# Kernel optimization log

Hardware: AMD Instinct MI355X
Metric: run time of the kernel (lower is better)

The kernel has to match this reference:

```python
"""Hybrid decoder trunk: DEPTH layers, each = pre-RMSNorm -> two parallel causal token mixers
(gated DeltaNet linear attention and a multi-scale causal pooling mixer) fed by one combined
input projection, merged with per-channel sigmoid gates and one output projection, residual add;
then pre-RMSNorm -> gated MLP with a causal depthwise convolution (ConvGLU style), residual add.
Final RMSNorm.

Input  x: (BATCH, SEQ, D_MODEL) float32
Output y: (BATCH, SEQ, D_MODEL)
"""
import jax, jax.numpy as jnp
from jax import lax
import numpy as np

D_MODEL = 2048
BATCH = 4
SEQ = 4096
DEPTH = 4

N_HEADS = 16
HEAD_DIM = 128
D_LIN = N_HEADS * HEAD_DIM
CONV_QKV = 4
CHUNK = 64
POOL_WINDOWS = (2, 4, 8, 16)
N_POOL_GROUPS = len(POOL_WINDOWS)
D_POOL = D_MODEL
POOL_GROUP_DIM = D_POOL // N_POOL_GROUPS
D_FF = 5632
CONV_FFN = 3
EPS = 1e-6
D_IN_PROJ = 4 * D_LIN + 2 * N_HEADS + D_POOL + 2 * D_MODEL


def rmsnorm(x, w):
    xf = x.astype(jnp.float32)
    y = xf * lax.rsqrt(jnp.mean(xf * xf, axis=-1, keepdims=True) + EPS)
    return (y * w.astype(jnp.float32)).astype(x.dtype)


def l2norm(x):
    xf = x.astype(jnp.float32)
    return xf * lax.rsqrt(jnp.sum(xf * xf, axis=-1, keepdims=True) + EPS)


def causal_dwconv(x, w):
    width = w.shape[0]
    seq = x.shape[1]
    xp = jnp.pad(x, ((0, 0), (width - 1, 0), (0, 0)))
    y = xp[:, 0:seq] * w[0]
    for j in range(1, width):
        y = y + xp[:, j:j + seq] * w[j]
    return y


def gated_delta_rule(q, k, v, g, beta):
    """Chunked gated delta rule.
    q, k: (B, S, H, Dk) (l2-normalised, q pre-scaled); v: (B, S, H, Dv); g: (B, S, H) log-decay;
    beta: (B, S, H). Recurrence: S_t = a_t S_{t-1} + beta_t k_t (v_t - a_t S_{t-1}^T k_t)^T,
    o_t = S_t^T q_t with a_t = exp(g_t). Returns (B, S, H, Dv) float32."""
    f32 = jnp.float32
    q, k, v, g, beta = (t.astype(f32) for t in (q, k, v, g, beta))
    bsz, seq, nh, dk = q.shape
    dv = v.shape[-1]
    pad = (-seq) % CHUNK
    if pad:
        q, k, v = (jnp.pad(t, ((0, 0), (0, pad), (0, 0), (0, 0))) for t in (q, k, v))
        g, beta = (jnp.pad(t, ((0, 0), (0, pad), (0, 0))) for t in (g, beta))
    n_chunks = (seq + pad) // CHUNK

    def to_chunks(t):
        return t.reshape(bsz, n_chunks, CHUNK, nh, t.shape[-1]).transpose(0, 3, 1, 2, 4)

    q, k, v = to_chunks(q), to_chunks(k), to_chunks(v)
    g = g.reshape(bsz, n_chunks, CHUNK, nh).transpose(0, 3, 1, 2)
    beta = beta.reshape(bsz, n_chunks, CHUNK, nh).transpose(0, 3, 1, 2)
    g = jnp.cumsum(g, axis=-1)

    tril = jnp.tril(jnp.ones((CHUNK, CHUNK), dtype=bool))
    strict = jnp.tril(jnp.ones((CHUNK, CHUNK), dtype=bool), k=-1)
    diff = g[..., :, None] - g[..., None, :]
    decay = jnp.exp(jnp.where(tril, diff, -jnp.inf))

    k_beta = k * beta[..., None]
    v_beta = v * beta[..., None]
    lmat = jnp.where(strict, jnp.einsum('bhnid,bhnjd->bhnij', k_beta, k) * decay, 0.0)
    amat = lmat + jnp.eye(CHUNK, dtype=f32)
    rhs = jnp.concatenate([v_beta, k_beta * jnp.exp(g)[..., None]], axis=-1)
    sol = lax.linalg.triangular_solve(amat, rhs, left_side=True, lower=True, unit_diagonal=True)
    u_val = sol[..., :dv]
    w_cum = sol[..., dv:]

    attn_intra = jnp.einsum('bhnid,bhnjd->bhnij', q, k) * decay
    q_decay = q * jnp.exp(g)[..., None]
    k_to_end = k * jnp.exp(g[..., -1:] - g)[..., None]
    chunk_decay = jnp.exp(g[..., -1])

    xs = tuple(jnp.moveaxis(t, 2, 0) for t in (u_val, w_cum, q_decay, attn_intra, k_to_end, chunk_decay))

    def step(state, inp):
        u_c, w_c, qd_c, at_c, ke_c, dec_c = inp
        v_new = u_c - jnp.einsum('bhcd,bhdv->bhcv', w_c, state)
        o_c = jnp.einsum('bhcd,bhdv->bhcv', qd_c, state) + jnp.einsum('bhij,bhjv->bhiv', at_c, v_new)
        state = state * dec_c[..., None, None] + jnp.einsum('bhcd,bhcv->bhdv', ke_c, v_new)
        return state, o_c

    state0 = jnp.zeros((bsz, nh, dk, dv), dtype=f32)
    _, o = lax.scan(step, state0, xs)
    o = o.transpose(1, 0, 3, 2, 4).reshape(bsz, n_chunks * CHUNK, nh, dv)
    return o[:, :seq]


def causal_multiscale_pool(u):
    """u: (B, S, G, Cg). Group g: trailing mean over the last POOL_WINDOWS[g] positions
    (fewer at the sequence start, padding excluded) minus the token itself. Cumulative-sum form."""
    seq = u.shape[1]
    uf = u.astype(jnp.float32)
    cs = jnp.pad(jnp.cumsum(uf, axis=1), ((0, 0), (1, 0), (0, 0), (0, 0)))
    t = jnp.arange(seq)
    outs = []
    for gi, win in enumerate(POOL_WINDOWS):
        hi = cs[:, 1:, gi]
        lo = cs[:, jnp.maximum(t + 1 - win, 0), gi]
        cnt = jnp.minimum(t + 1, win).astype(jnp.float32)
        outs.append((hi - lo) / cnt[None, :, None])
    pooled = jnp.stack(outs, axis=2)
    return (pooled - uf).astype(u.dtype)


def setup_inputs(seed: int = 0) -> dict:
    key = jax.random.key(seed)
    ks = jax.random.split(key, 20)
    f32 = jnp.float32

    def nrm(k, shape, scale):
        return jax.random.normal(k, shape, f32) * scale

    def gain(k, shape):
        return 1.0 + 0.02 * jax.random.normal(k, shape, f32)

    x = jax.random.normal(ks[0], (BATCH, SEQ, D_MODEL), f32)
    a_init = jax.random.uniform(ks[4], (DEPTH, N_HEADS), f32, 1.0, 16.0)
    dt = jnp.exp(jax.random.uniform(ks[5], (DEPTH, N_HEADS), f32, np.log(1e-3), np.log(1e-1)))
    dt_bias = dt + jnp.log(-jnp.expm1(-dt))
    return {
        "x": x,
        "norm_mix_w": gain(ks[1], (DEPTH, D_MODEL)),
        "w_in": nrm(ks[2], (DEPTH, D_MODEL, D_IN_PROJ), D_MODEL ** -0.5),
        "conv_qkv_w": nrm(ks[3], (DEPTH, CONV_QKV, 3 * D_LIN), CONV_QKV ** -0.5),
        "a_log": jnp.log(a_init),
        "dt_bias": dt_bias,
        "gdn_norm_w": gain(ks[6], (DEPTH, HEAD_DIM)),
        "pool_w": nrm(ks[7], (DEPTH, N_POOL_GROUPS, POOL_GROUP_DIM, POOL_GROUP_DIM), POOL_GROUP_DIM ** -0.5),
        "pool_scale": gain(ks[8], (DEPTH, D_POOL)),
        "w_out": nrm(ks[9], (DEPTH, D_MODEL, D_MODEL), D_MODEL ** -0.5),
        "norm_ffn_w": gain(ks[10], (DEPTH, D_MODEL)),
        "w_up": nrm(ks[11], (DEPTH, D_MODEL, 2 * D_FF), D_MODEL ** -0.5),
        "conv_ffn_w": nrm(ks[12], (DEPTH, CONV_FFN, D_FF), CONV_FFN ** -0.5),
        "conv_ffn_b": nrm(ks[13], (DEPTH, D_FF), 0.02),
        "w_down": nrm(ks[14], (DEPTH, D_FF, D_MODEL), D_FF ** -0.5),
        "norm_final_w": gain(ks[15], (D_MODEL,)),
    }


def reference(x, norm_mix_w, w_in, conv_qkv_w, a_log, dt_bias, gdn_norm_w, pool_w, pool_scale,
              w_out, norm_ffn_w, w_up, conv_ffn_w, conv_ffn_b, w_down, norm_final_w):
    bsz, seq, _ = x.shape
    splits = np.cumsum([D_LIN, D_LIN, D_LIN, D_LIN, N_HEADS, N_HEADS, D_POOL, D_MODEL]).tolist()
    for l in range(DEPTH):
        h = rmsnorm(x, norm_mix_w[l])
        proj = jnp.einsum('bsd,de->bse', h, w_in[l])
        q, k, v, z, b_raw, a_raw, p_in, g_a, g_b = jnp.split(proj, splits, axis=-1)

        qkv = jax.nn.silu(causal_dwconv(jnp.concatenate([q, k, v], axis=-1), conv_qkv_w[l]))
        q, k, v = jnp.split(qkv, 3, axis=-1)
        q = l2norm(q.reshape(bsz, seq, N_HEADS, HEAD_DIM)) * (HEAD_DIM ** -0.5)
        k = l2norm(k.reshape(bsz, seq, N_HEADS, HEAD_DIM))
        v = v.reshape(bsz, seq, N_HEADS, HEAD_DIM)
        beta = jax.nn.sigmoid(b_raw.astype(jnp.float32))
        g_log = -jnp.exp(a_log[l].astype(jnp.float32)) * jax.nn.softplus(
            a_raw.astype(jnp.float32) + dt_bias[l].astype(jnp.float32))
        o = gated_delta_rule(q, k, v, g_log, beta).astype(x.dtype)
        o = rmsnorm(o, gdn_norm_w[l]) * jax.nn.silu(z.reshape(bsz, seq, N_HEADS, HEAD_DIM))
        y_a = o.reshape(bsz, seq, D_LIN)

        pooled = causal_multiscale_pool(p_in.reshape(bsz, seq, N_POOL_GROUPS, POOL_GROUP_DIM))
        y_b = jnp.einsum('bsgc,gcd->bsgd', pooled, pool_w[l]).reshape(bsz, seq, D_POOL) * pool_scale[l]

        mixed = jax.nn.sigmoid(g_a) * y_a + jax.nn.sigmoid(g_b) * y_b
        x = x + jnp.einsum('bsd,de->bse', mixed, w_out[l])

        h = rmsnorm(x, norm_ffn_w[l])
        gate, up = jnp.split(jnp.einsum('bsd,df->bsf', h, w_up[l]), 2, axis=-1)
        gate = causal_dwconv(gate, conv_ffn_w[l]) + conv_ffn_b[l]
        x = x + jnp.einsum('bsf,fd->bsd', jax.nn.gelu(gate, approximate=False) * up, w_down[l])
    return rmsnorm(x, norm_final_w)
```

## Files before the change

### kernel.hip

```cpp
#include <hip/hip_runtime.h>
#include <cstdio>
#include <cstdint>

namespace pg8 {
#define PG8_LAS __attribute__((address_space(3)))
typedef unsigned short bf16_t;
typedef short bf16x8 __attribute__((ext_vector_type(8)));
typedef float f32x4 __attribute__((ext_vector_type(4)));
typedef unsigned u32x4 __attribute__((ext_vector_type(4)));
constexpr int BM = 256, BK = 64, HALF = 128, HTB = HALF * BK * 2  , STAGE_BYTES = 8 * HTB, NXCD = 8, WGM = 8;

__host__ __device__ __forceinline__ int lds_byte(int r, int c) { const int st = (r >> 4) * 2 + (c >> 5), rr = r & 15, cc = c & 31, ob = rr * 64 + cc * 2; return st * 1024 + (ob ^ (((ob >> 9) & 1) << 5)); }
__host__ __device__ __forceinline__ void stage_rc(int b, int& R, int& C) { const int st = b / 1024, sb = b % 1024, swz = sb ^ (((sb >> 9) & 1) << 5); R = (st >> 1) * 16 + swz / 64; C = (st & 1) * 32 + (swz % 64) / 2; }
__host__ __device__ __forceinline__ int perm32(int rho) { const int n = rho >> 4, i = rho & 15; return 8 * (i >> 2) + 4 * n + (i & 3); }

struct Unit { int pm, pn; };
struct Gemm { const bf16_t* A; const bf16_t* Bt; int M, N, K, lda, ldb, agrp; };

struct StaticOrder {
    int nM, nN, nwg, G, c;
    __host__ __device__ void init(int M, int N, int G_, int c_) { nM = M / BM; nN = N / BM; nwg = nM * nN; G = G_; c = c_; }
    __host__ __device__ bool next(int i, Unit& u) const {
        const long L = (long)i * G + c; if (L >= nwg) return false;
        int wgid = (int)L; { const int q = nwg / NXCD, r = nwg % NXCD, xcd = wgid % NXCD, off = wgid / NXCD; wgid = (xcd < r ? xcd * (q + 1) : r * (q + 1) + (xcd - r) * q) + off; }
        const int nig = WGM * nN, gid = wgid / nig, fm = gid * WGM, gsz = (nM - fm) < WGM ? (nM - fm) : WGM;
        u.pm = fm + ((wgid % nig) % gsz); u.pn = (wgid % nig) / gsz; return true;
    }
    __device__ __forceinline__ void a_ready(const Unit&) const {}
    __device__ __forceinline__ void done(const Unit&) const {}
};

__device__ __forceinline__ unsigned cvt_pk_bf16(float lo, float hi) { unsigned r; asm volatile("v_cvt_pk_bf16_f32 %0, %1, %2" : "=v"(r) : "v"(lo), "v"(hi)); return r; }
typedef float f32x2 __attribute__((ext_vector_type(2)));

struct EpiBf16 {
    static constexpr bool PERM = true, AFTER_DRAIN = false;
    bf16_t* O; int ldc;
    __device__ __forceinline__ void operator()(const f32x4 (&acc)[2][2][4][2], const Unit& u, int wr, int wc, int fr, int fq) const {
        const int row0 = u.pm * BM + wr * 64 + fr; const int col0 = u.pn * BM + wc * 32 + 8 * fq;
#pragma unroll
        for (int ai = 0; ai < 2; ++ai)
#pragma unroll
            for (int m = 0; m < 4; ++m) { bf16_t* rowp = O + (size_t)(row0 + ai * HALF + m * 16) * ldc + col0;
#pragma unroll
                for (int bj = 0; bj < 2; ++bj) { const f32x4 v0 = acc[ai][bj][m][0], v1 = acc[ai][bj][m][1];
                    u32x4 w; w.x = cvt_pk_bf16(v0[0], v0[1]); w.y = cvt_pk_bf16(v0[2], v0[3]); w.z = cvt_pk_bf16(v1[0], v1[1]); w.w = cvt_pk_bf16(v1[2], v1[3]);
                    *(u32x4*)(rowp + bj * HALF) = w; } }
    }
};
struct EpiResF32 {
    static constexpr bool PERM = false, AFTER_DRAIN = false;
    const float* base; float* out; int ldc;
    __device__ __forceinline__ void operator()(const f32x4 (&acc)[2][2][4][2], const Unit& u, int wr, int wc, int fr, int fq) const {
        const int row0 = u.pm * BM + wr * 64 + fr, col0 = u.pn * BM + wc * 32 + 4 * fq;
#pragma unroll
        for (int ai = 0; ai < 2; ++ai)
#pragma unroll
            for (int m = 0; m < 4; ++m) { const size_t off = (size_t)(row0 + ai * HALF + m * 16) * ldc + col0;
                f32x4 bs[2][2];
#pragma unroll
                for (int bj = 0; bj < 2; ++bj)
#pragma unroll
                    for (int n = 0; n < 2; ++n) bs[bj][n] = *(const f32x4*)(base + off + bj * HALF + n * 16);
#pragma unroll
                for (int bj = 0; bj < 2; ++bj)
#pragma unroll
                    for (int n = 0; n < 2; ++n) *(f32x4*)(out + off + bj * HALF + n * 16) = bs[bj][n] + acc[ai][bj][m][n];
                asm volatile("" ::: "memory"); }
    }
};

__device__ __forceinline__ f32x2 gelu_pk(f32x2 v) {
    const f32x2 av = __builtin_elementwise_abs(v), d = av * 0.2316418882f + 1.0f;
    f32x2 t; t.x = __builtin_amdgcn_rcpf(d.x); t.y = __builtin_amdgcn_rcpf(d.y);
    f32x2 q = t * 0.5307027145f + (-0.7265760135f); q = q * t + 0.7107068705f; q = q * t + (-0.142248368f); q = q * t + 0.127414796f; q = q * t;
    const f32x2 s = (v * v) * (-0.72134752044f);
    f32x2 e; e.x = __builtin_amdgcn_exp2f(s.x); e.y = __builtin_amdgcn_exp2f(s.y);
    const f32x2 m = v * (q * e), r = v - m;
    f32x2 o; o.x = v.x < 0.f ? m.x : r.x; o.y = v.y < 0.f ? m.y : r.y; return o;
}
template <int N> __device__ __forceinline__ float row_ror(float x) { return __builtin_bit_cast(float, __builtin_amdgcn_update_dpp(0, __builtin_bit_cast(int, x), 0x120 + N, 0xf, 0xf, false)); }
struct EpiGlu {
    static constexpr bool PERM = true, AFTER_DRAIN = false;
    bf16_t* ACT; const float* cw; const float* cb; float* edge; PG8_LAS float* xb; int dff;
    __device__ __forceinline__ void operator()(const f32x4 (&acc)[2][2][4][2], const Unit& u, int wr, int wc, int fr, int fq) const {
        const int f0 = u.pn * 128 + wc * 32 + 8 * fq;
        if (fr >= 14) {
#pragma unroll
            for (int ai = 0; ai < 2; ++ai) { PG8_LAS f32x4* p = (PG8_LAS f32x4*)(xb + ((((wr * 2 + ai) * 4 + wc) * 2 + (fr - 14)) * 32 + 8 * fq)); p[0] = acc[ai][0][3][0]; p[1] = acc[ai][0][3][1]; }
        }
        asm volatile("s_waitcnt lgkmcnt(0)" ::: "memory"); __builtin_amdgcn_s_barrier(); asm volatile("" ::: "memory");
        f32x4 w0[2], w1[2], w2[2], bb[2];
#pragma unroll
        for (int n = 0; n < 2; ++n) { w0[n] = *(const f32x4*)(cw + f0 + 4 * n); w1[n] = *(const f32x4*)(cw + dff + f0 + 4 * n); w2[n] = *(const f32x4*)(cw + 2 * dff + f0 + 4 * n); bb[n] = *(const f32x4*)(cb + f0 + 4 * n); }
        const bool seq_start = (u.pm & 15) == 0;
#pragma unroll
        for (int ai = 0; ai < 2; ++ai) {
            f32x4 pr1[2], pr2[2];
            if (wr == 1 || ai == 1) { const int swr = (wr == 1) ? 0 : 1, sai = (wr == 1) ? ai : 0; const PG8_LAS f32x4* p = (const PG8_LAS f32x4*)(xb + ((((swr * 2 + sai) * 4 + wc) * 2) * 32 + 8 * fq));
                const f32x4 a0 = p[0], a1 = p[1], b0 = p[8], b1 = p[9]; pr1[0] = b0; pr1[1] = b1; pr2[0] = (fr == 0) ? a0 : b0; pr2[1] = (fr == 0) ? a1 : b1; }
            else { pr1[0] = pr1[1] = pr2[0] = pr2[1] = (f32x4){0.f, 0.f, 0.f, 0.f}; }
            const bool defer_blk = (ai == 0) && (wr == 0) && !seq_start;
#pragma unroll
            for (int m = 0; m < 4; ++m) {
                const int row = u.pm * BM + ai * HALF + wr * 64 + m * 16 + fr; u32x4 w;
#pragma unroll
                for (int n = 0; n < 2; ++n) { const f32x4 g = acc[ai][0][m][n], up = acc[ai][1][m][n]; f32x4 r1, r2, a;
                    r1[0] = row_ror<1>(g[0]); r1[1] = row_ror<1>(g[1]); r1[2] = row_ror<1>(g[2]); r1[3] = row_ror<1>(g[3]);
                    r2[0] = row_ror<2>(g[0]); r2[1] = row_ror<2>(g[1]); r2[2] = row_ror<2>(g[2]); r2[3] = row_ror<2>(g[3]);
#pragma unroll
                    for (int e = 0; e < 4; ++e) { const float p1 = (fr >= 1) ? r1[e] : pr1[n][e], p2 = (fr >= 2) ? r2[e] : pr2[n][e]; a[e] = w0[n][e] * p2 + w1[n][e] * p1 + w2[n][e] * g[e] + bb[n][e]; }
                    pr1[n] = r1; pr2[n] = r2;
                    const f32x2 x0 = gelu_pk((f32x2){a[0], a[1]}), x1 = gelu_pk((f32x2){a[2], a[3]});
                    const unsigned lo = cvt_pk_bf16(x0.x * up[0], x0.y * up[1]), hi = cvt_pk_bf16(x1.x * up[2], x1.y * up[3]);
                    if (n == 0) { w.x = lo; w.y = hi; } else { w.z = lo; w.w = hi; } }
                if (defer_blk && m == 0 && fr < 2) { float* eg = edge + ((size_t)((1 * 64 + u.pm) * 2 + fr)) * dff + f0; float* eu = edge + ((size_t)((2 * 64 + u.pm) * 2 + fr)) * dff + f0;
                    *(f32x4*)eg = acc[0][0][0][0]; *(f32x4*)(eg + 4) = acc[0][0][0][1]; *(f32x4*)eu = acc[0][1][0][0]; *(f32x4*)(eu + 4) = acc[0][1][0][1]; }
                else *(u32x4*)(ACT + (size_t)row * dff + f0) = w;
                if (ai == 1 && wr == 1 && m == 3 && fr >= 14) { float* el = edge + ((size_t)((0 * 64 + u.pm) * 2 + (fr - 14))) * dff + f0; *(f32x4*)el = acc[1][0][3][0]; *(f32x4*)(el + 4) = acc[1][0][3][1]; }
            }
        }
    }
};

template <class Epi, class Sched, bool ALIGN_EPI = false, bool SP2 = false>
__device__ __forceinline__ void gemm_phase(PG8_LAS unsigned char* lds, const Gemm g, const Sched& S, const Epi& E) {
    int tid_ = threadIdx.x; asm volatile("" : "+v"(tid_));
    const int tid = tid_, wid = __builtin_amdgcn_readfirstlane(tid >> 6), lane = tid & 63, wr = wid >> 2, wc = wid & 3, fr = lane & 15, fq = lane >> 4;
    const int K = g.K, nt = K / BK;
    unsigned voffA[2], voffB[2];
#pragma unroll
    for (int i = 0; i < 2; ++i) { int R, C; stage_rc(tid * 16 + i * 8192, R, C); const int Rb = Epi::PERM ? ((R & ~31) + perm32(R & 31)) : R;
        voffA[i] = (unsigned)(R * g.lda + C) * 2u; voffB[i] = (unsigned)(Rb * g.ldb + C) * 2u; }
    const size_t kstep = (size_t)(BK * 2);
    const size_t hsA = (size_t)HALF * g.lda * 2, hsB = (size_t)HALF * g.ldb * 2;
    const size_t tsA = 2 * hsA, tsB = 2 * hsB;
#define PG8_UA(u) ((const char*)g.A + (size_t)(u).pm * tsA + (g.agrp ? (size_t)((u).pn / g.agrp) * (size_t)K * 2 : (size_t)0))
#define PG8_UB(u) ((const char*)g.Bt + (size_t)(u).pn * tsB)
    const unsigned ldsw = (unsigned)wid * 1024u;
    const int aoff = lds_byte(wr * 64 + fr, fq * 8), boff = lds_byte(wc * 32 + fr, fq * 8);
#define PG8_SA(b, h) (((b) * 2 + (h)) * HTB)
#define PG8_SB(b, h) ((4 + (b) * 2 + (h)) * HTB)
#define PG8_STAGE(bufoff, gbase, voff) do { _Pragma("unroll") for (int _i = 0; _i < 2; ++_i) \
        __builtin_amdgcn_global_load_lds((const unsigned*)((const char*)(gbase) + (voff)[_i]), (PG8_LAS unsigned*)(lds + (bufoff) + ldsw + _i * 8192), 16, 0, 0); } while (0)
#define PG8_LDA(dst, b, h) do { _Pragma("unroll") for (int m = 0; m < 4; ++m) _Pragma("unroll") for (int k = 0; k < 2; ++k) dst[m][k] = *(const PG8_LAS bf16x8*)(lds + PG8_SA(b, h) + aoff + m * 2048 + k * 1024); } while (0)
#define PG8_LDB(dst, b, h) do { _Pragma("unroll") for (int n = 0; n < 2; ++n) _Pragma("unroll") for (int k = 0; k < 2; ++k) dst[n][k] = *(const PG8_LAS bf16x8*)(lds + PG8_SB(b, h) + boff + n * 2048 + k * 1024); } while (0)
#define PG8_MMA(ai, bj, At, Bt) do { __builtin_amdgcn_s_setprio(1); _Pragma("unroll") for (int m = 0; m < 4; ++m) _Pragma("unroll") for (int n = 0; n < 2; ++n) _Pragma("unroll") for (int k = 0; k < 2; ++k) \
        acc[ai][bj][m][n] = __builtin_amdgcn_mfma_f32_16x16x32_bf16(Bt[n][k], At[m][k], acc[ai][bj][m][n], 0, 0, 0); __builtin_amdgcn_s_setprio(0); } while (0)
#define PG8_WAIT_V(n) asm volatile("s_waitcnt vmcnt(" #n ")" ::: "memory")
#define PG8_WAIT_L(n) asm volatile("s_waitcnt lgkmcnt(" #n ")" ::: "memory")
#define PG8_BAR __builtin_amdgcn_s_barrier()
#define PG8_SCHED __builtin_amdgcn_sched_barrier(0)
    Unit cur, nxt; int ui = 0;
    if (!S.next(0, cur)) return;
    f32x4 acc[2][2][4][2];
#pragma unroll
    for (int a = 0; a < 2; ++a)
#pragma unroll
        for (int b = 0; b < 2; ++b)
#pragma unroll
            for (int m = 0; m < 4; ++m)
#pragma unroll
                for (int n = 0; n < 2; ++n) acc[a][b][m][n] = (f32x4){0.f, 0.f, 0.f, 0.f};
    bf16x8 At[4][2], B0[2][2], B1[2][2];
    const char* cA = PG8_UA(cur); const char* cB = PG8_UB(cur);
    S.a_ready(cur);
    if constexpr (SP2) {
        PG8_STAGE(PG8_SB(0, 0), cB, voffB); PG8_STAGE(PG8_SB(0, 1), cB + hsB, voffB); PG8_STAGE(PG8_SA(0, 0), cA, voffA); PG8_STAGE(PG8_SA(0, 1), cA + hsA, voffA);
        if (wr == 1) PG8_BAR;
        PG8_WAIT_V(2); PG8_BAR;
        PG8_STAGE(PG8_SB(1, 0), cB + kstep, voffB); PG8_STAGE(PG8_SA(1, 0), cA + kstep, voffA); PG8_STAGE(PG8_SB(1, 1), cB + hsB + kstep, voffB);
        PG8_WAIT_V(6); PG8_BAR;
    } else {
        PG8_STAGE(PG8_SB(0, 0), cB, voffB); PG8_STAGE(PG8_SA(0, 0), cA, voffA); PG8_STAGE(PG8_SB(0, 1), cB + hsB, voffB); PG8_STAGE(PG8_SA(0, 1), cA + hsA, voffA);
        if (wr == 1) PG8_BAR;
        PG8_WAIT_V(4); PG8_BAR;
        PG8_STAGE(PG8_SB(1, 0), cB + kstep, voffB); PG8_STAGE(PG8_SA(1, 0), cA + kstep, voffA); PG8_STAGE(PG8_SB(1, 1), cB + hsB + kstep, voffB);
        PG8_WAIT_V(6); PG8_BAR;
    }
    for (;;) {
        const bool has_next = S.next(ui + 1, nxt);
        const char* nA = has_next ? PG8_UA(nxt) : cA; const char* nB = has_next ? PG8_UB(nxt) : cB;
        for (int t = 0; t < nt; t += 2) {
            const bool last = (t == nt - 2);
            const char* a1 = cA + (size_t)(t + 1) * kstep;
            const char* a2 = last ? nA : cA + (size_t)(t + 2) * kstep; const char* b2 = last ? nB : cB + (size_t)(t + 2) * kstep;
            const char* a3 = a2 + kstep; const char* b3 = b2 + kstep;
            if (last && has_next) S.a_ready(nxt);
            if constexpr (SP2) {
            PG8_LDB(B0, 0, 0); PG8_LDB(B1, 0, 1); PG8_SCHED; PG8_LDA(At, 0, 0); PG8_STAGE(PG8_SA(1, 1), a1 + hsA, voffA);
            PG8_WAIT_V(8); PG8_WAIT_L(0); PG8_BAR; PG8_MMA(0, 0, At, B0); PG8_MMA(0, 1, At, B1); PG8_BAR; PG8_SCHED;
            PG8_LDA(At, 0, 1); PG8_STAGE(PG8_SB(0, 0), b2, voffB); PG8_STAGE(PG8_SB(0, 1), b2 + hsB, voffB); PG8_STAGE(PG8_SA(0, 0), a2, voffA);
            PG8_WAIT_V(8); PG8_WAIT_L(0); PG8_BAR; PG8_MMA(1, 0, At, B0); PG8_MMA(1, 1, At, B1); PG8_BAR; PG8_SCHED;
            PG8_LDB(B0, 1, 0); PG8_LDB(B1, 1, 1); PG8_SCHED; PG8_LDA(At, 1, 0); PG8_STAGE(PG8_SA(0, 1), a2 + hsA, voffA);
            PG8_WAIT_V(8); PG8_WAIT_L(0); PG8_BAR; PG8_MMA(0, 0, At, B0); PG8_MMA(0, 1, At, B1); PG8_BAR; PG8_SCHED;
            PG8_LDA(At, 1, 1); PG8_STAGE(PG8_SB(1, 0), b3, voffB); PG8_STAGE(PG8_SB(1, 1), b3 + hsB, voffB); PG8_STAGE(PG8_SA(1, 0), a3, voffA);
            PG8_WAIT_V(8); PG8_WAIT_L(0); PG8_BAR; PG8_MMA(1, 0, At, B0); PG8_MMA(1, 1, At, B1); PG8_BAR; PG8_SCHED;
            } else {
            PG8_LDB(B0, 0, 0); PG8_SCHED; PG8_LDA(At, 0, 0); PG8_STAGE(PG8_SA(1, 1), a1 + hsA, voffA);
            PG8_WAIT_L(8); PG8_BAR; PG8_WAIT_L(0); PG8_MMA(0, 0, At, B0); PG8_BAR; PG8_SCHED;
            PG8_LDB(B1, 0, 1); PG8_STAGE(PG8_SB(0, 0), b2, voffB);
            PG8_BAR; PG8_WAIT_L(0); PG8_MMA(0, 1, At, B1); PG8_BAR;
            PG8_LDA(At, 0, 1); PG8_STAGE(PG8_SA(0, 0), a2, voffA);
            PG8_BAR; PG8_WAIT_L(0); PG8_MMA(1, 0, At, B0); PG8_BAR; PG8_SCHED;
            PG8_STAGE(PG8_SB(0, 1), b2 + hsB, voffB);
            PG8_WAIT_V(6); PG8_BAR; PG8_MMA(1, 1, At, B1); PG8_BAR;
            PG8_LDB(B0, 1, 0); PG8_SCHED; PG8_LDA(At, 1, 0); PG8_STAGE(PG8_SA(0, 1), a2 + hsA, voffA);
            PG8_WAIT_L(8); PG8_BAR; PG8_WAIT_L(0); PG8_MMA(0, 0, At, B0); PG8_BAR; PG8_SCHED;
            PG8_LDB(B1, 1, 1); PG8_STAGE(PG8_SB(1, 0), b3, voffB);
            PG8_BAR; PG8_WAIT_L(0); PG8_MMA(0, 1, At, B1); PG8_BAR;
            PG8_LDA(At, 1, 1); PG8_STAGE(PG8_SA(1, 0), a3, voffA);
            PG8_BAR; PG8_WAIT_L(0); PG8_MMA(1, 0, At, B0); PG8_BAR; PG8_SCHED;
            PG8_STAGE(PG8_SB(1, 1), b3 + hsB, voffB);
            PG8_WAIT_V(6); PG8_BAR; PG8_MMA(1, 1, At, B1); PG8_BAR;
            }
        }
        if constexpr (ALIGN_EPI) { if (wr == 0) PG8_BAR; }
        if constexpr (!Epi::AFTER_DRAIN) { E(acc, cur, wr, wc, fr, fq); S.done(cur); }
        if (!has_next) break;
#pragma unroll
        for (int a = 0; a < 2; ++a)
#pragma unroll
            for (int b = 0; b < 2; ++b)
#pragma unroll
                for (int m = 0; m < 4; ++m)
#pragma unroll
                    for (int n = 0; n < 2; ++n) acc[a][b][m][n] = (f32x4){0.f, 0.f, 0.f, 0.f};
        cur = nxt; cA = nA; cB = nB; ++ui;
        if constexpr (ALIGN_EPI) { if (wr == 1) PG8_BAR; }
    }
    PG8_WAIT_V(0);
    if constexpr (!ALIGN_EPI) { if (wr == 0) PG8_BAR; }
    PG8_BAR;
    if constexpr (Epi::AFTER_DRAIN) { E.fused(acc, cur, wr, wc, fr, fq, lds, wid, lane); S.done(cur); }
#undef PG8_UA
#undef PG8_UB
#undef PG8_SA
#undef PG8_SB
#undef PG8_STAGE
#undef PG8_LDA
#undef PG8_LDB
#undef PG8_MMA
#undef PG8_WAIT_V
#undef PG8_WAIT_L
#undef PG8_BAR
#undef PG8_SCHED
}
}

typedef unsigned short bf16;
typedef short bf16x8 __attribute__((ext_vector_type(8)));
typedef float f32x4 __attribute__((ext_vector_type(4)));
typedef unsigned v4u __attribute__((ext_vector_type(4)));
typedef unsigned v2u __attribute__((ext_vector_type(2)));
typedef float f32x2_t __attribute__((ext_vector_type(2)));
#define LAS __attribute__((address_space(3)))
#define DI __device__ __forceinline__
constexpr int D = 2048, BATCH = 4, SEQ = 4096, DEPTH = 4, NH = 16, HD = 128, DFF = 5632;
constexpr int M = BATCH * SEQ;
constexpr int NPROJ = 14336;
constexpr int NIN = 14368;
constexpr int C_Q = 0, C_K = 2048, C_V = 4096, C_Z = 6144, C_P = 8192, C_GA = 10240, C_GB = 12288;
constexpr float EPS = 1e-6f;
constexpr int NWAVES = 8, NTHREADS = 512;

constexpr size_t MiB = 1u << 20;
constexpr size_t WS_CTL = 0;
constexpr size_t WS_WIN = 1 * MiB;
constexpr size_t WS_WOUT = 226 * MiB;
constexpr size_t WS_WUP = 258 * MiB;
constexpr size_t WS_WDN = 434 * MiB;
constexpr size_t WS_WPL = 522 * MiB;
constexpr size_t WS_H = 530 * MiB;
constexpr size_t WS_BA = 594 * MiB;
constexpr size_t WS_BETA = 596 * MiB;
constexpr size_t WS_G = 597 * MiB;
constexpr size_t WS_PROJ = 598 * MiB;
constexpr size_t WS_BIG2 = 1046 * MiB;
constexpr size_t WS_O = 1430 * MiB;
constexpr size_t WS_POOLED = 1558 * MiB;
constexpr size_t WS_YB = 1622 * MiB;
constexpr size_t WS_MIXED = 1686 * MiB;
constexpr size_t WS_EDGE = 1750 * MiB;
constexpr size_t WS_END = 1760 * MiB;
static_assert(WS_WIN + (size_t)4 * NIN * D * 2 <= WS_WOUT && WS_WUP + (size_t)4 * 2 * DFF * D * 2 <= WS_WDN && WS_WDN + (size_t)4 * D * DFF * 2 <= WS_WPL, "ws map");
static_assert(WS_PROJ + (size_t)M * NPROJ * 2 <= WS_BIG2 && WS_BIG2 + (size_t)3 * M * D * 4 <= WS_O, "ws map");

struct Ctx { const float* in[16]; float* out; unsigned char* ws; };
typedef LAS const unsigned long long* PTab;
DI unsigned long long tab_ld(PTab T, int i) { const unsigned long long v = T[i]; const unsigned lo = __builtin_amdgcn_readfirstlane((unsigned)v), hi = __builtin_amdgcn_readfirstlane((unsigned)(v >> 32)); return ((unsigned long long)hi << 32) | lo; }
#define GAS __attribute__((address_space(1)))
DI const float* inp(PTab T, int i) { return (const float*)(const GAS float*)tab_ld(T, i); }
DI float* outp(PTab T) { return (float*)(GAS float*)tab_ld(T, 16); }
DI unsigned char* wsp(PTab T) { return (unsigned char*)(GAS unsigned char*)tab_ld(T, 17); }
enum { I_X = 0, I_NMW, I_WIN, I_CQW, I_ALOG, I_DTB, I_GNW, I_PW, I_PS, I_WOUT, I_NFW, I_WUP, I_CFW, I_CFB, I_WDN, I_NFIN };

DI int otid() { int t = threadIdx.x; asm volatile("" : "+v"(t)); return t; }
DI float bf2f(bf16 b) { return __uint_as_float(((unsigned)b) << 16); }
DI unsigned f2bf(float f) { unsigned u = __float_as_uint(f); return (u + 0x7fffu + ((u >> 16) & 1u)) >> 16; }
DI unsigned pk2(float lo, float hi) { return f2bf(lo) | (f2bf(hi) << 16); }
DI float lo16(unsigned w) { return __uint_as_float(w << 16); }
DI float hi16(unsigned w) { return __uint_as_float(w & 0xffff0000u); }
DI float wave_sum(float v) {
#pragma unroll
    for (int o = 1; o < 64; o <<= 1) v += __shfl_xor(v, o);
    return v;
}
DI float sigmoidf_(float x) { return 1.0f / (1.0f + expf(-x)); }
DI float siluf_(float x) { return x / (1.0f + expf(-x)); }
DI float softplusf_(float x) { return fmaxf(x, 0.f) + log1pf(expf(-fabsf(x))); }
DI float fexp(float x) { return __builtin_amdgcn_exp2f(x * 1.4426950408889634f); }
DI float frcp(float x) { return __builtin_amdgcn_rcpf(x); }
DI float frsq(float x) { return __builtin_amdgcn_rsqf(x); }
DI float fsigmoid(float x) { return frcp(1.0f + fexp(-x)); }
DI float fsilu(float x) { return x * frcp(1.0f + fexp(-x)); }
DI float gelu_erf(float x) { return 0.5f * x * (1.0f + erff(x * 0.70710678118654752f)); }

DI void transpose_item(const float* W, int ldw, int src_col0, int k0, bf16* WT, int K, int dst_row0, LAS float* scr, int lane) {
#pragma unroll 8
    for (int i = 0; i < 32; ++i) { const int kk = 2 * i + (lane >> 5); scr[kk * 33 + (lane & 31)] = W[(size_t)(k0 + kk) * ldw + src_col0 + (lane & 31)]; }
    asm volatile("s_waitcnt lgkmcnt(0)" ::: "memory");
    const int c = lane & 7;
#pragma unroll
    for (int j = 0; j < 4; ++j) { const int n = (lane >> 3) + 8 * j; const LAS float* s = scr + (8 * c) * 33 + n;
        v4u o; o.x = pk2(s[0 * 33], s[1 * 33]); o.y = pk2(s[2 * 33], s[3 * 33]); o.z = pk2(s[4 * 33], s[5 * 33]); o.w = pk2(s[6 * 33], s[7 * 33]);
        *(v4u*)(WT + (size_t)(dst_row0 + n) * K + k0 + 8 * c) = o; }
    asm volatile("s_waitcnt lgkmcnt(0)" ::: "memory");
}
constexpr int IT_IN = (D / 64) * (NIN / 32), IT_OUT = (D / 64) * (D / 32), IT_UP = (D / 64) * (2 * DFF / 32), IT_DN = (DFF / 64) * (D / 32), IT_PL = 4 * (512 / 64) * (512 / 32);
constexpr int IT_LAYER = IT_IN + IT_OUT + IT_UP + IT_DN + IT_PL;
DI void ph_convert(PTab T, LAS unsigned char* lds) {
    const int tid = otid(), lane = tid & 63, wave = __builtin_amdgcn_readfirstlane(tid >> 6), gw = blockIdx.x * NWAVES + wave, ngw = gridDim.x * NWAVES; (void)lane; (void)gw; (void)ngw;
    unsigned char* const ws = wsp(T); (void)ws;
    LAS float* scr = (LAS float*)(lds + wave * 16384);
    for (int it = gw; it < DEPTH * IT_LAYER; it += ngw) {
        const int l = it / IT_LAYER; int r = it % IT_LAYER;
        if (r < IT_IN) { const int nblk = NIN / 32, kb = r / nblk, nb = r % nblk; const int n0 = 32 * nb;
            const int sc = n0 < 8192 ? n0 : (n0 < NPROJ ? n0 + 32 : 8192 + (n0 - NPROJ));
            transpose_item(inp(T, I_WIN) + (size_t)l * D * NIN, NIN, sc, 64 * kb, (bf16*)(ws + WS_WIN) + (size_t)l * NIN * D, D, n0, scr, lane); continue; }
        r -= IT_IN;
        if (r < IT_OUT) { const int nblk = D / 32, kb = r / nblk, nb = r % nblk;
            transpose_item(inp(T, I_WOUT) + (size_t)l * D * D, D, 32 * nb, 64 * kb, (bf16*)(ws + WS_WOUT) + (size_t)l * D * D, D, 32 * nb, scr, lane); continue; }
        r -= IT_OUT;
        if (r < IT_UP) { const int nblk = 2 * DFF / 32, kb = r / nblk, nb = r % nblk;
            const int n0 = 32 * nb, sc = ((n0 >> 7) & 1) * DFF + 128 * (n0 >> 8) + (n0 & 127);
            transpose_item(inp(T, I_WUP) + (size_t)l * D * 2 * DFF, 2 * DFF, sc, 64 * kb, (bf16*)(ws + WS_WUP) + (size_t)l * 2 * DFF * D, D, n0, scr, lane); continue; }
        r -= IT_UP;
        if (r < IT_DN) { const int nblk = D / 32, kb = r / nblk, nb = r % nblk;
            transpose_item(inp(T, I_WDN) + (size_t)l * DFF * D, D, 32 * nb, 64 * kb, (bf16*)(ws + WS_WDN) + (size_t)l * D * DFF, DFF, 32 * nb, scr, lane); continue; }
        r -= IT_DN;
        { const int g = r / 128, rr = r % 128, kb = rr / 16, nb = rr % 16;
            transpose_item(inp(T, I_PW) + (size_t)(l * 4 + g) * 512 * 512, 512, 32 * nb, 64 * kb, (bf16*)(ws + WS_WPL) + (size_t)l * D * 512, 512, g * 512 + 32 * nb, scr, lane); }
    }
}

DI void ph_rmsnorm_bf16(const float* x, const float* w, bf16* out) {
    const int tid = otid(), lane = tid & 63, wave = __builtin_amdgcn_readfirstlane(tid >> 6), gw = blockIdx.x * NWAVES + wave, ngw = gridDim.x * NWAVES;
    for (int m = gw; m < M; m += ngw) {
        const f32x4* xr = (const f32x4*)(x + (size_t)m * D) + lane; f32x4 v[8]; float s = 0.f;
#pragma unroll
        for (int j = 0; j < 8; ++j) { v[j] = xr[64 * j]; s += (v[j].x * v[j].x + v[j].y * v[j].y) + (v[j].z * v[j].z + v[j].w * v[j].w); }
        const float rstd = 1.0f / sqrtf(wave_sum(s) * (1.0f / D) + EPS);
        v2u* o = (v2u*)(out + (size_t)m * D) + lane;
#pragma unroll
        for (int j = 0; j < 8; ++j) { const f32x4 ww = ((const f32x4*)w)[lane + 64 * j]; v2u p; p.x = pk2(v[j].x * rstd * ww.x, v[j].y * rstd * ww.y); p.y = pk2(v[j].z * rstd * ww.z, v[j].w * rstd * ww.w); o[64 * j] = p; }
    }
}
DI void ph_rmsnorm_f32(const float* x, const float* w, float* out) {
    const int tid = otid(), lane = tid & 63, wave = __builtin_amdgcn_readfirstlane(tid >> 6), gw = blockIdx.x * NWAVES + wave, ngw = gridDim.x * NWAVES;
    for (int m = gw; m < M; m += ngw) {
        const f32x4* xr = (const f32x4*)(x + (size_t)m * D) + lane; f32x4 v[8]; float s = 0.f;
#pragma unroll
        for (int j = 0; j < 8; ++j) { v[j] = xr[64 * j]; s += (v[j].x * v[j].x + v[j].y * v[j].y) + (v[j].z * v[j].z + v[j].w * v[j].w); }
        const float rstd = 1.0f / sqrtf(wave_sum(s) * (1.0f / D) + EPS);
        f32x4* o = (f32x4*)(out + (size_t)m * D) + lane;
#pragma unroll
        for (int j = 0; j < 8; ++j) { const f32x4 ww = ((const f32x4*)w)[lane + 64 * j]; o[64 * j] = (f32x4){v[j].x * rstd * ww.x, v[j].y * rstd * ww.y, v[j].z * rstd * ww.z, v[j].w * rstd * ww.w}; }
    }
}

DI void ph_ba(PTab T, int l) {
    const int tid = otid(), lane = tid & 63, wave = __builtin_amdgcn_readfirstlane(tid >> 6), gw = blockIdx.x * NWAVES + wave, ngw = gridDim.x * NWAVES; (void)lane; (void)gw; (void)ngw;
    unsigned char* const ws = wsp(T); (void)ws;
    const bf16* H = (const bf16*)(ws + WS_H); const bf16* Wt = (const bf16*)(ws + WS_WIN) + ((size_t)l * NIN + NPROJ) * D; float* BA = (float*)(ws + WS_BA);
    const int r = lane & 15, g = lane >> 4;
    for (int wt = gw; wt < M / 16; wt += ngw) {
        const bf16* ap = H + (size_t)(wt * 16 + r) * D + 8 * g; const bf16* b0p = Wt + (size_t)r * D + 8 * g; const bf16* b1p = Wt + (size_t)(16 + r) * D + 8 * g;
        f32x4 acc0 = {0.f, 0.f, 0.f, 0.f}, acc1 = {0.f, 0.f, 0.f, 0.f};
#pragma unroll 4
        for (int k0 = 0; k0 < D; k0 += 32) { const bf16x8 a = *(const bf16x8*)(ap + k0), b0 = *(const bf16x8*)(b0p + k0), b1 = *(const bf16x8*)(b1p + k0);
            acc0 = __builtin_amdgcn_mfma_f32_16x16x32_bf16(a, b0, acc0, 0, 0, 0); acc1 = __builtin_amdgcn_mfma_f32_16x16x32_bf16(a, b1, acc1, 0, 0, 0); }
#pragma unroll
        for (int j = 0; j < 4; ++j) { float* o = BA + (size_t)(wt * 16 + 4 * g + j) * 32; o[r] = acc0[j]; o[16 + r] = acc1[j]; }
    }
}

DI void ph_qkvconv_naive(PTab T, int l) {
    const int tid = otid(), lane = tid & 63, wave = __builtin_amdgcn_readfirstlane(tid >> 6), gw = blockIdx.x * NWAVES + wave, ngw = gridDim.x * NWAVES; (void)lane; (void)gw; (void)ngw;
    unsigned char* const ws = wsp(T); (void)ws;
    const bf16* P = (const bf16*)(ws + WS_PROJ); const float* cw = inp(T, I_CQW) + (size_t)l * 4 * 3 * D;
    float* QN = (float*)(ws + WS_BIG2); float* KN = QN + (size_t)M * D; float* VN = KN + (size_t)M * D;
    for (int task = gw; task < M * NH; task += ngw) {
        const int m = task >> 4, hh = task & 15, t = m & (SEQ - 1);
#pragma unroll
        for (int sec = 0; sec < 3; ++sec) {
            const int col = sec * D + hh * HD + 2 * lane; float a0 = 0.f, a1 = 0.f;
#pragma unroll
            for (int j = 0; j < 4; ++j) { const int tt = t - 3 + j; if (tt >= 0) { const unsigned w = *(const unsigned*)(P + (size_t)(m - 3 + j) * NPROJ + col);
                    a0 += cw[(size_t)j * 3 * D + col] * lo16(w); a1 += cw[(size_t)j * 3 * D + col + 1] * hi16(w); } }
            a0 = siluf_(a0); a1 = siluf_(a1);
            float* dst = (sec == 0 ? QN : sec == 1 ? KN : VN) + (size_t)m * D + hh * HD + 2 * lane;
            if (sec < 2) { const float ss = wave_sum(a0 * a0 + a1 * a1); float sc = 1.0f / sqrtf(ss + EPS); if (sec == 0) sc *= 0.08838834764831845f; a0 *= sc; a1 *= sc; }
            dst[0] = a0; dst[1] = a1;
        }
        if (lane == 0) { const float* ba = (const float*)(ws + WS_BA) + (size_t)m * 32;
            ((float*)(ws + WS_BETA))[(size_t)m * 16 + hh] = sigmoidf_(ba[hh]);
            ((float*)(ws + WS_G))[(size_t)m * 16 + hh] = -expf(inp(T, I_ALOG)[l * NH + hh]) * softplusf_(ba[16 + hh] + inp(T, I_DTB)[l * NH + hh]); }
    }
}
DI void ph_gdn_naive(PTab T, LAS unsigned char* lds) {
    const int tid = otid(), unit0 = blockIdx.x, nunits_stride = gridDim.x;
    unsigned char* const ws = wsp(T);
    const float* QN = (const float*)(ws + WS_BIG2); const float* KN = QN + (size_t)M * D; const float* VN = KN + (size_t)M * D;
    const float* BETA = (const float*)(ws + WS_BETA); const float* G = (const float*)(ws + WS_G); float* O = (float*)(ws + WS_O);
    constexpr int TB = 16;
    LAS float* kl = (LAS float*)lds;
    LAS float* ql = kl + TB * 144;
    LAS float* vl = ql + TB * 144;
    LAS float* bl = vl + TB * 128;
    const int j = tid >> 2, p = tid & 3;
    for (int u = unit0; u < BATCH * NH; u += nunits_stride) {
        const int b = u >> 4, hh = u & 15; float S[32];
#pragma unroll
        for (int i = 0; i < 32; ++i) S[i] = 0.f;
        for (int t0 = 0; t0 < SEQ; t0 += TB) {
            __syncthreads();
            for (int e = tid; e < TB * 128; e += NTHREADS) { const int tt = e >> 7, cc = e & 127; const size_t gi = (size_t)(b * SEQ + t0 + tt) * D + hh * HD + cc;
                kl[tt * 144 + (cc >> 5) * 36 + (cc & 31)] = KN[gi]; ql[tt * 144 + (cc >> 5) * 36 + (cc & 31)] = QN[gi]; vl[tt * 128 + cc] = VN[gi]; }
            if (tid < TB) { const size_t gi = (size_t)(b * SEQ + t0 + tid) * 16 + hh; bl[tid * 2] = BETA[gi]; bl[tid * 2 + 1] = expf(G[gi]); }
            __syncthreads();
            for (int tt = 0; tt < TB; ++tt) {
                const float beta = bl[tt * 2], a = bl[tt * 2 + 1]; const LAS float* kp = kl + tt * 144 + p * 36; const LAS float* qp = ql + tt * 144 + p * 36;
                float kk[32]; float d = 0.f;
#pragma unroll
                for (int i = 0; i < 32; ++i) { kk[i] = kp[i]; d += S[i] * kk[i]; }
                d += __shfl_xor(d, 1); d += __shfl_xor(d, 2);
                const float vn = beta * (vl[tt * 128 + j] - a * d); float oo = 0.f;
#pragma unroll
                for (int i = 0; i < 32; ++i) { S[i] = a * S[i] + kk[i] * vn; oo += S[i] * qp[i]; }
                oo += __shfl_xor(oo, 1); oo += __shfl_xor(oo, 2);
                if (p == 0) O[(size_t)(b * SEQ + t0 + tt) * D + hh * HD + j] = oo;
            }
        }
    }
}
template <int WIN> DI void pooled_run(const bf16* P, bf16* PO, int m0, int col) {
    float r0[WIN], r1[WIN], s0 = 0.f, s1 = 0.f; const int t0 = m0 & (SEQ - 1);
#pragma unroll
    for (int j = 0; j < WIN; ++j) { const unsigned w = (t0 - WIN + j >= 0) ? *(const unsigned*)(P + (size_t)(m0 - WIN + j) * NPROJ + col) : 0u; r0[j] = lo16(w); r1[j] = hi16(w); s0 += r0[j]; s1 += r1[j]; }
    for (int base = 0; base < 128; base += WIN) {
        unsigned w[WIN];
#pragma unroll
        for (int j = 0; j < WIN; ++j) w[j] = *(const unsigned*)(P + (size_t)(m0 + base + j) * NPROJ + col);
#pragma unroll
        for (int j = 0; j < WIN; ++j) { const float x0 = lo16(w[j]), x1 = hi16(w[j]); s0 += x0 - r0[j]; s1 += x1 - r1[j]; r0[j] = x0; r1[j] = x1;
            const int t = t0 + base + j; const float inv = frcp((float)((t + 1) < WIN ? (t + 1) : WIN));
            *(unsigned*)(PO + (size_t)(m0 + base + j) * D + col) = pk2(s0 * inv - x0, s1 * inv - x1); }
    }
}
DI void ph_pooled(PTab T) {
    unsigned char* const ws = wsp(T); const bf16* P = (const bf16*)(ws + WS_PROJ) + C_P; bf16* PO = (bf16*)(ws + WS_POOLED);
    const int tid = otid();
    for (int e = blockIdx.x * NTHREADS + tid; e < (M / 128) * (D / 2); e += gridDim.x * NTHREADS) {
        const int c2 = e & 1023, rb = e >> 10, col = 2 * c2, gi = c2 >> 8, m0 = rb * 128;
        if (gi == 0) pooled_run<2>(P, PO, m0, col); else if (gi == 1) pooled_run<4>(P, PO, m0, col); else if (gi == 2) pooled_run<8>(P, PO, m0, col); else pooled_run<16>(P, PO, m0, col);
    }
}
DI void ph_mix(PTab T, int l) {
    const int tid = otid(); unsigned char* const ws = wsp(T);
    const bf16* P = (const bf16*)(ws + WS_PROJ); const bf16* Y = (const bf16*)(ws + WS_O); const float* SSO = (const float*)(ws + WS_G); const bf16* YB = (const bf16*)(ws + WS_YB); bf16* MX = (bf16*)(ws + WS_MIXED);
    const float* gnw = inp(T, I_GNW) + l * HD; const float* ps = inp(T, I_PS) + l * D;
    for (int e = blockIdx.x * NTHREADS + tid; e < M * (D / 8); e += gridDim.x * NTHREADS) {
        const int m = e >> 8, cb = e & 255, col = 8 * cb, hh = cb >> 4;
        const v4u o = *(const v4u*)(Y + (size_t)m * D + col), z = *(const v4u*)(P + (size_t)m * NPROJ + C_Z + col), ga = *(const v4u*)(P + (size_t)m * NPROJ + C_GA + col),
                  gb = *(const v4u*)(P + (size_t)m * NPROJ + C_GB + col), yb = *(const v4u*)(YB + (size_t)m * D + col);
        const float rstd = frsq(SSO[(size_t)m * 16 + hh] * (1.0f / HD) + EPS);
        const f32x4 g0 = *(const f32x4*)(gnw + (col & 127)), g1 = *(const f32x4*)(gnw + (col & 127) + 4), s0 = *(const f32x4*)(ps + col), s1 = *(const f32x4*)(ps + col + 4);
        v4u r;
#pragma unroll
        for (int i = 0; i < 4; ++i) { const float gl = (i < 2) ? g0[2 * i] : g1[2 * i - 4], gh = (i < 2) ? g0[2 * i + 1] : g1[2 * i - 3], sl = (i < 2) ? s0[2 * i] : s1[2 * i - 4], sh = (i < 2) ? s0[2 * i + 1] : s1[2 * i - 3];
            const float a = fsigmoid(lo16(ga[i])) * (lo16(o[i]) * rstd * gl * fsilu(lo16(z[i]))) + fsigmoid(lo16(gb[i])) * lo16(yb[i]) * sl;
            const float c = fsigmoid(hi16(ga[i])) * (hi16(o[i]) * rstd * gh * fsilu(hi16(z[i]))) + fsigmoid(hi16(gb[i])) * hi16(yb[i]) * sh;
            r[i] = pk2(a, c); }
        *(v4u*)(MX + (size_t)m * D + col) = r;
    }
}
DI void ph_glu_fix(PTab T, int l) {
    unsigned char* const ws = wsp(T); const float* edge = (const float*)(ws + WS_EDGE); bf16* ACT = (bf16*)(ws + WS_BIG2);
    const float* cw = inp(T, I_CFW) + (size_t)l * 3 * DFF; const float* cb = inp(T, I_CFB) + (size_t)l * DFF;
    const int tid = otid();
    for (int e = blockIdx.x * NTHREADS + tid; e < 64 * DFF; e += gridDim.x * NTHREADS) {
        const int pm = e / DFF, f = e % DFF; if ((pm & 15) == 0) continue;
        const float gm2 = edge[((size_t)((0 * 64 + pm - 1) * 2 + 0)) * DFF + f], gm1 = edge[((size_t)((0 * 64 + pm - 1) * 2 + 1)) * DFF + f];
        const float g0 = edge[((size_t)((1 * 64 + pm) * 2 + 0)) * DFF + f], g1 = edge[((size_t)((1 * 64 + pm) * 2 + 1)) * DFF + f];
        const float u0 = edge[((size_t)((2 * 64 + pm) * 2 + 0)) * DFF + f], u1 = edge[((size_t)((2 * 64 + pm) * 2 + 1)) * DFF + f];
        const float w0 = cw[f], w1 = cw[DFF + f], w2 = cw[2 * DFF + f], bb = cb[f];
        ACT[(size_t)(pm * 256) * DFF + f] = (bf16)f2bf(gelu_erf(w0 * gm2 + w1 * gm1 + w2 * g0 + bb) * u0);
        ACT[(size_t)(pm * 256 + 1) * DFF + f] = (bf16)f2bf(gelu_erf(w0 * gm1 + w1 * g0 + w2 * g1 + bb) * u1);
    }
}
typedef float f32x16 __attribute__((ext_vector_type(16)));
typedef __bf16 bf16x2_t __attribute__((ext_vector_type(2)));
DI unsigned cvtpk(float lo, float hi) { const f32x2_t v = {lo, hi}; const bf16x2_t b = __builtin_convertvector(v, bf16x2_t); return __builtin_bit_cast(unsigned, b); }
DI bf16x8 mk8(float a0, float a1, float a2, float a3, float a4, float a5, float a6, float a7) { v4u p; p.x = cvtpk(a0, a1); p.y = cvtpk(a2, a3); p.z = cvtpk(a4, a5); p.w = cvtpk(a6, a7); return __builtin_bit_cast(bf16x8, p); }
#define MFMA32(a, b, c) __builtin_amdgcn_mfma_f32_32x32x16_bf16((a), (b), (c), 0, 0, 0)
#define PACK_STEP(x, s) mk8((x)[8 * (s)], (x)[8 * (s) + 1], (x)[8 * (s) + 2], (x)[8 * (s) + 3], (x)[8 * (s) + 4], (x)[8 * (s) + 5], (x)[8 * (s) + 6], (x)[8 * (s) + 7])
DI f32x16 zero16() { f32x16 z; for (int i = 0; i < 16; ++i) z[i] = 0.f; return z; }
DI bf16x8 frag_row(const LAS float* p) { const f32x4 a = *(const LAS f32x4*)p, b = *(const LAS f32x4*)(p + 4); return mk8(a.x, a.y, a.z, a.w, b.x, b.y, b.z, b.w); }
DI bf16x8 frag_row_s(const LAS float* p, const LAS float* f) { const f32x4 a = *(const LAS f32x4*)p, b = *(const LAS f32x4*)(p + 4), fa = *(const LAS f32x4*)f, fb = *(const LAS f32x4*)(f + 4);
    return mk8(a.x * fa.x, a.y * fa.y, a.z * fa.z, a.w * fa.w, b.x * fb.x, b.y * fb.y, b.z * fb.z, b.w * fb.w); }
DI bf16x8 frag_col(const LAS float* p, int stride) { return mk8(p[0], p[stride], p[2 * stride], p[3 * stride], p[4 * stride], p[5 * stride], p[6 * stride], p[7 * stride]); }

constexpr int OFF_WT = 0, OFF_QDT = 16384, OFF_KE = 32768, OFF_ATT = 49152, OFF_U = 55296, MAIN_BYTES = 49152, ATT_BYTES = 6144, UNIT_BYTES = 71680;
constexpr int NUNITS = BATCH * NH * (SEQ / 64);
static_assert((size_t)NUNITS * UNIT_BYTES <= 384 * MiB, "gdn image fits its region");
constexpr int QS = 132, LS = 68;
constexpr int L_QN = 0, L_KN = 64 * QS * 4, L_VN = 2 * 64 * QS * 4, L_LM = 3 * 64 * QS * 4, L_TM = L_LM + 64 * LS * 4, L_VEC = L_TM + 64 * LS * 4;
static_assert(L_VEC + 5 * 256 <= 161792, "chunk-local LDS map");

#define LDS_BAR() do { asm volatile("s_waitcnt lgkmcnt(0)" ::: "memory"); __builtin_amdgcn_s_barrier(); asm volatile("" ::: "memory"); } while (0)
struct ChunkIn { unsigned raw[3][11]; float b_raw, a_raw; };
DI void gdn_chunk_load(PTab T, int unit, ChunkIn& in, int lane, int w) {
    unsigned char* const ws = wsp(T);
    const int bh = unit >> 6, n = unit & 63, b = bh >> 4, hh = bh & 15, m0 = b * SEQ + n * 64;
    const bf16* P = (const bf16*)(ws + WS_PROJ) + (size_t)hh * HD + 2 * lane;
#pragma unroll
    for (int sec = 0; sec < 3; ++sec)
#pragma unroll
        for (int i = 0; i < 11; ++i) { const int rr = 8 * w - 3 + i; in.raw[sec][i] = (n * 64 + rr >= 0) ? *(const unsigned*)(P + (size_t)(m0 + rr) * NPROJ + sec * D) : 0u; }
    if (w == 0) { const float* ba = (const float*)(ws + WS_BA) + (size_t)(m0 + lane) * 32; in.b_raw = ba[hh]; in.a_raw = ba[16 + hh]; } else { in.b_raw = 0.f; in.a_raw = 0.f; }
}
DI void gdn_chunk_unit(PTab T, int l, LAS unsigned char* lds, int unit, int next_unit, ChunkIn& in) {
    const int tid = otid(), lane = tid & 63, w = __builtin_amdgcn_readfirstlane(tid >> 6), c = lane & 31, h = lane >> 5;
    unsigned char* const ws = wsp(T);
    const int bh = unit >> 6, hh = bh & 15;
    LAS float* QN = (LAS float*)(lds + L_QN); LAS float* KN = (LAS float*)(lds + L_KN); LAS float* VN = (LAS float*)(lds + L_VN);
    LAS float* LM = (LAS float*)(lds + L_LM); LAS float* TM = (LAS float*)(lds + L_TM);
    LAS float* VG = (LAS float*)(lds + L_VEC); LAS float* VBETA = VG + 64; LAS float* VEG = VG + 128; LAS float* VEKE = VG + 192; LAS float* VBEG = VG + 256;
    unsigned char* const ub = ws + WS_BIG2 + (size_t)unit * UNIT_BYTES;
    {
        const float* cw = inp(T, I_CQW) + (size_t)l * 4 * 3 * D + hh * HD + 2 * lane;
#pragma unroll
        for (int sec = 0; sec < 3; ++sec) {
            float w0[4], w1[4];
#pragma unroll
            for (int j = 0; j < 4; ++j) { w0[j] = cw[(size_t)j * 3 * D + sec * D]; w1[j] = cw[(size_t)j * 3 * D + sec * D + 1]; }
            LAS float* dst = (sec == 0 ? QN : sec == 1 ? KN : VN) + 2 * lane;
#pragma unroll
            for (int r = 0; r < 8; ++r) {
                float a0 = 0.f, a1 = 0.f;
#pragma unroll
                for (int j = 0; j < 4; ++j) { a0 += w0[j] * lo16(in.raw[sec][r + j]); a1 += w1[j] * hi16(in.raw[sec][r + j]); }
                a0 = fsilu(a0); a1 = fsilu(a1);
                if (sec < 2) { const float ss = wave_sum(a0 * a0 + a1 * a1); float sc = frsq(ss + EPS); if (sec == 0) sc *= 0.08838834764831845f; a0 *= sc; a1 *= sc; }
                *(LAS f32x2_t*)(dst + (8 * w + r) * QS) = (f32x2_t){a0, a1};
            }
        }
        if (w == 0) {
            const float beta = sigmoidf_(in.b_raw); const float g = -expf(inp(T, I_ALOG)[l * NH + hh]) * softplusf_(in.a_raw + inp(T, I_DTB)[l * NH + hh]);
            float G = g;
#pragma unroll
            for (int o = 1; o < 64; o <<= 1) { const float t = __shfl_up(G, o); if (lane >= o) G += t; }
            const float G63 = __shfl(G, 63); const float eg = expf(G);
            VG[lane] = G; VBETA[lane] = beta; VEG[lane] = eg; VEKE[lane] = expf(G63 - G); VBEG[lane] = beta * eg;
            if (lane == 63) ((float*)(ws + WS_BETA))[unit] = eg;
        }
        if (next_unit >= 0) gdn_chunk_load(T, next_unit, in, lane, w);
    }
    LDS_BAR();
    if (w < 3) {
        const int ti = (w == 0) ? 0 : 1, tj = (w == 2) ? 1 : 0;
        f32x16 acc = zero16();
#pragma unroll
        for (int ks = 0; ks < 8; ++ks) acc = MFMA32(frag_row(KN + (32 * ti + c) * QS + 16 * ks + 8 * h), frag_row(KN + (32 * tj + c) * QS + 16 * ks + 8 * h), acc);
        const int jp = 32 * tj + c; const float Gj = VG[jp];
#pragma unroll
        for (int g4 = 0; g4 < 4; ++g4) { const int ip0 = 32 * ti + 8 * g4 + 4 * h; const f32x4 Gi = *(const LAS f32x4*)(VG + ip0), Bi = *(const LAS f32x4*)(VBETA + ip0);
#pragma unroll
            for (int q = 0; q < 4; ++q) { const int ip = ip0 + q; LM[ip * LS + jp] = (ip > jp) ? Bi[q] * acc[4 * g4 + q] * fexp(Gi[q] - Gj) : 0.f; } }
    }
    LDS_BAR();
    if (w == 0) {
        const int blk = h; const LAS float* Lp = LM + (32 * blk) * LS + 32 * blk; float t[32];
#pragma unroll
        for (int ii = 0; ii < 32; ++ii) {
            float a = (c == ii) ? 1.f : 0.f;
#pragma unroll
            for (int j4 = 0; j4 < (ii + 3) / 4; ++j4) { const f32x4 lv = *(const LAS f32x4*)(Lp + ii * LS + 4 * j4);
#pragma unroll
                for (int q = 0; q < 4; ++q) if (4 * j4 + q < ii) a -= lv[q] * t[4 * j4 + q]; }
            t[ii] = a;
        }
#pragma unroll
        for (int ii = 0; ii < 32; ++ii) TM[(32 * blk + ii) * LS + 32 * blk + c] = t[ii];
        asm volatile("s_waitcnt lgkmcnt(0)" ::: "memory");
        f32x16 x = zero16();
#pragma unroll
        for (int ks = 0; ks < 2; ++ks) x = MFMA32(frag_row(LM + (32 + c) * LS + 16 * ks + 8 * h), frag_col(TM + (16 * ks + 8 * h) * LS + c, LS), x);
        f32x16 y = zero16();
#pragma unroll
        for (int s = 0; s < 2; ++s) { const LAS float* tp = TM + (32 + c) * LS + 32 + 16 * s + 4 * h; const f32x4 a = *(const LAS f32x4*)tp, bq = *(const LAS f32x4*)(tp + 8);
            y = MFMA32(mk8(a.x, a.y, a.z, a.w, bq.x, bq.y, bq.z, bq.w), PACK_STEP(x, s), y); }
#pragma unroll
        for (int g4 = 0; g4 < 4; ++g4)
#pragma unroll
            for (int q = 0; q < 4; ++q) TM[(32 + 8 * g4 + 4 * h + q) * LS + c] = -y[4 * g4 + q];
    } else if (w < 4) {
        const int tj = (w == 3) ? 1 : 0, ti = (w == 1) ? 0 : 1, t3 = w - 1;
        f32x16 acc = zero16();
#pragma unroll
        for (int ks = 0; ks < 8; ++ks) acc = MFMA32(frag_row(KN + (32 * tj + c) * QS + 16 * ks + 8 * h), frag_row(QN + (32 * ti + c) * QS + 16 * ks + 8 * h), acc);
        const int ip = 32 * ti + c; const float Gi = VG[ip];
#pragma unroll
        for (int g4 = 0; g4 < 4; ++g4) { const int jp0 = 32 * tj + 8 * g4 + 4 * h; const f32x4 Gj = *(const LAS f32x4*)(VG + jp0);
#pragma unroll
            for (int q = 0; q < 4; ++q) acc[4 * g4 + q] = (ip >= jp0 + q) ? acc[4 * g4 + q] * fexp(Gi - Gj[q]) : 0.f; }
        *(bf16x8*)(ub + OFF_ATT + (t3 * 2 + 0) * 1024 + lane * 16) = PACK_STEP(acc, 0);
        *(bf16x8*)(ub + OFF_ATT + (t3 * 2 + 1) * 1024 + lane * 16) = PACK_STEP(acc, 1);
    } else if (w < 6) {
        const int ti = w - 4; const float e = VEG[32 * ti + c];
#pragma unroll
        for (int d = 0; d < 4; ++d)
#pragma unroll
            for (int s = 0; s < 2; ++s) { const LAS float* p = QN + (32 * ti + c) * QS + 32 * d + 16 * s + 4 * h; const f32x4 a = *(const LAS f32x4*)p, bq = *(const LAS f32x4*)(p + 8);
                *(bf16x8*)(ub + OFF_QDT + ((d * 2 + ti) * 2 + s) * 1024 + lane * 16) = mk8(a.x * e, a.y * e, a.z * e, a.w * e, bq.x * e, bq.y * e, bq.z * e, bq.w * e); }
    } else {
        const int tj = w - 6;
#pragma unroll
        for (int s = 0; s < 2; ++s) { const int tok0 = 32 * tj + 16 * s + 4 * h; const f32x4 fa = *(const LAS f32x4*)(VEKE + tok0), fb = *(const LAS f32x4*)(VEKE + tok0 + 8);
#pragma unroll
            for (int d = 0; d < 4; ++d) { const LAS float* p = KN + tok0 * QS + 32 * d + c;
                *(bf16x8*)(ub + OFF_KE + ((d * 2 + tj) * 2 + s) * 1024 + lane * 16) = mk8(p[0] * fa.x, p[QS] * fa.y, p[2 * QS] * fa.z, p[3 * QS] * fa.w, p[8 * QS] * fb.x, p[9 * QS] * fb.y, p[10 * QS] * fb.z, p[11 * QS] * fb.w); } }
    }
    LDS_BAR();
    {
        const int d = w >> 1, ti = w & 1; f32x16 acc = zero16();
#pragma unroll
        for (int ks = 0; ks < 4; ++ks) if (ks < 2 || ti == 1)
            acc = MFMA32(frag_col(KN + (16 * ks + 8 * h) * QS + 32 * d + c, QS), frag_row_s(TM + (32 * ti + c) * LS + 16 * ks + 8 * h, VBEG + 16 * ks + 8 * h), acc);
#pragma unroll
        for (int i = 0; i < 16; ++i) acc[i] = -acc[i];
        *(bf16x8*)(ub + OFF_WT + ((d * 2 + ti) * 2 + 0) * 1024 + lane * 16) = PACK_STEP(acc, 0);
        *(bf16x8*)(ub + OFF_WT + ((d * 2 + ti) * 2 + 1) * 1024 + lane * 16) = PACK_STEP(acc, 1);
    }
    {
        const int vt = w >> 1, ti = 1 - (w & 1); f32x16 acc = zero16();
#pragma unroll
        for (int ks = 0; ks < 4; ++ks) if (ks < 2 || ti == 1)
            acc = MFMA32(frag_row_s(TM + (32 * ti + c) * LS + 16 * ks + 8 * h, VBETA + 16 * ks + 8 * h), frag_col(VN + (16 * ks + 8 * h) * QS + 32 * vt + c, QS), acc);
        *(bf16x8*)(ub + OFF_U + ((ti * 4 + vt) * 2 + 0) * 1024 + lane * 16) = PACK_STEP(acc, 0);
        *(bf16x8*)(ub + OFF_U + ((ti * 4 + vt) * 2 + 1) * 1024 + lane * 16) = PACK_STEP(acc, 1);
    }
    LDS_BAR();
}
DI void ph_gdn_chunks(PTab T, int l, LAS unsigned char* lds) {
    const int per = NUNITS / gridDim.x, u0 = blockIdx.x * per, u1 = (blockIdx.x == gridDim.x - 1) ? NUNITS : u0 + per;
    const int tid = otid(), lane = tid & 63, w = __builtin_amdgcn_readfirstlane(tid >> 6);
    ChunkIn in; if (u0 < u1) gdn_chunk_load(T, u0, in, lane, w);
    for (int unit = u0; unit < u1; ++unit) gdn_chunk_unit(T, l, lds, unit, unit + 1 < u1 ? unit + 1 : -1, in);
}

constexpr int SC_ATT = 3 * MAIN_BYTES, SC_SSX = SC_ATT + 2 * ATT_BYTES, SC_END = SC_SSX + 2048;
#define SCAN_BAR() do { asm volatile("" ::: "memory"); __builtin_amdgcn_s_barrier(); asm volatile("" ::: "memory"); } while (0)
DI f32x16 unpack16(const bf16x8 a, const bf16x8 b) {
    const v4u ua = __builtin_bit_cast(v4u, a), ub = __builtin_bit_cast(v4u, b); f32x16 r;
#pragma unroll
    for (int i = 0; i < 4; ++i) { r[2 * i] = lo16(ua[i]); r[2 * i + 1] = hi16(ua[i]); r[8 + 2 * i] = lo16(ub[i]); r[8 + 2 * i + 1] = hi16(ub[i]); }
    return r;
}
DI void ph_gdn_scan(PTab T, LAS unsigned char* lds, int bh) {
    const int tid = otid(), lane = tid & 63, w = __builtin_amdgcn_readfirstlane(tid >> 6), c = lane & 31, h = lane >> 5;
    unsigned char* const ws = wsp(T);
    const unsigned char* const gb = ws + WS_BIG2 + (size_t)bh * 64 * UNIT_BYTES;
    const int b = bh >> 4, hh = bh & 15;
    if (w >= 4) {
        const int lw = w - 4;
        float* const sso = (float*)(ws + WS_G) + (size_t)(b * SEQ) * 16 + hh;
#define DMA_MAIN(nn) do { const unsigned char* src_ = gb + (size_t)(nn) * UNIT_BYTES; LAS unsigned char* dst_ = lds + ((nn) % 3) * MAIN_BYTES; \
        _Pragma("unroll") for (int f_ = 0; f_ < 12; ++f_) __builtin_amdgcn_global_load_lds((const unsigned*)(src_ + (lw + 4 * f_) * 1024 + lane * 16), (LAS unsigned*)(dst_ + (lw + 4 * f_) * 1024), 16, 0, 0); } while (0)
#define DMA_ATT(nn) do { const unsigned char* src_ = gb + (size_t)(nn) * UNIT_BYTES + OFF_ATT; LAS unsigned char* dst_ = lds + SC_ATT + ((nn) & 1) * ATT_BYTES; \
        for (int f_ = lw; f_ < 6; f_ += 4) __builtin_amdgcn_global_load_lds((const unsigned*)(src_ + f_ * 1024 + lane * 16), (LAS unsigned*)(dst_ + f_ * 1024), 16, 0, 0); } while (0)
        DMA_ATT(0); DMA_MAIN(0); DMA_MAIN(1);
        asm volatile("s_waitcnt vmcnt(12)" ::: "memory"); SCAN_BAR();
        for (int n = 0; n < 64; ++n) {
            if (n + 1 < 64) DMA_ATT(n + 1);
            if (n + 2 < 64) { DMA_MAIN(n + 2); }
            if (n > 0 && lw == 0) {
                const LAS float* sx = (const LAS float*)(lds + SC_SSX + ((n - 1) & 1) * 1024);
                sso[(size_t)((n - 1) * 64 + lane) * 16] = (sx[lane] + sx[64 + lane]) + (sx[128 + lane] + sx[192 + lane]);
            }
            if (n + 2 < 64) asm volatile("s_waitcnt vmcnt(12) lgkmcnt(0)" ::: "memory"); else asm volatile("s_waitcnt vmcnt(0) lgkmcnt(0)" ::: "memory");
            SCAN_BAR();
        }
        if (lw == 0) { const LAS float* sx = (const LAS float*)(lds + SC_SSX + (63 & 1) * 1024); sso[(size_t)(63 * 64 + lane) * 16] = (sx[lane] + sx[64 + lane]) + (sx[128 + lane] + sx[192 + lane]); }
#undef DMA_MAIN
#undef DMA_ATT
        return;
    }
    const float decv = ((const float*)(ws + WS_BETA))[bh * 64 + lane];
    bf16* const Yb = (bf16*)(ws + WS_O) + (size_t)(b * SEQ + c) * D + hh * HD + 32 * w + 4 * h;
    const unsigned char* const ubase = gb + OFF_U + (w * 2) * 1024 + lane * 16;
    f32x16 S[4], P0, P1;
#pragma unroll
    for (int d = 0; d < 4; ++d) S[d] = zero16();
    { const bf16x8 a0 = *(const bf16x8*)(ubase), a1 = *(const bf16x8*)(ubase + 1024), b0 = *(const bf16x8*)(ubase + 8192), b1 = *(const bf16x8*)(ubase + 8192 + 1024);
      P0 = unpack16(a0, a1); P1 = unpack16(b0, b1); }
    asm volatile("s_waitcnt vmcnt(0)" ::: "memory"); SCAN_BAR();
    for (int n = 0; n < 64; ++n) {
        const LAS unsigned char* buf = lds + (n % 3) * MAIN_BYTES; const LAS unsigned char* abuf = lds + SC_ATT + (n & 1) * ATT_BYTES;
        const float dec0 = __shfl(decv, n);
        const int nn = (n + 1 < 64) ? n + 1 : n;
        const bf16x8 ua0 = *(const bf16x8*)(ubase + (size_t)nn * UNIT_BYTES), ua1 = *(const bf16x8*)(ubase + (size_t)nn * UNIT_BYTES + 1024),
                     ub0 = *(const bf16x8*)(ubase + (size_t)nn * UNIT_BYTES + 8192), ub1 = *(const bf16x8*)(ubase + (size_t)nn * UNIT_BYTES + 8192 + 1024);
        f32x16 O0 = zero16(), O1 = zero16();
#define FR(off, idx) (*(const LAS bf16x8*)(buf + (off) + (idx) * 1024 + lane * 16))
#define FA(idx) (*(const LAS bf16x8*)(abuf + (idx) * 1024 + lane * 16))
#pragma unroll
        for (int d = 0; d < 4; ++d)
#pragma unroll
            for (int s = 0; s < 2; ++s) { const bf16x8 sb = PACK_STEP(S[d], s);
                P0 = MFMA32(FR(OFF_WT, (d * 2 + 0) * 2 + s), sb, P0); P1 = MFMA32(FR(OFF_WT, (d * 2 + 1) * 2 + s), sb, P1);
                O0 = MFMA32(sb, FR(OFF_QDT, (d * 2 + 0) * 2 + s), O0); O1 = MFMA32(sb, FR(OFF_QDT, (d * 2 + 1) * 2 + s), O1); asm volatile("" ::: "memory"); }
        float dec = dec0; asm volatile("" : "+v"(dec) : "v"(P0[15]), "v"(P1[15]));
        const bf16x8 v00 = PACK_STEP(P0, 0), v01 = PACK_STEP(P0, 1), v10 = PACK_STEP(P1, 0), v11 = PACK_STEP(P1, 1);
#pragma unroll
        for (int d = 0; d < 4; ++d) {
#pragma unroll
            for (int i = 0; i < 16; ++i) S[d][i] *= dec;
            S[d] = MFMA32(FR(OFF_KE, (d * 2 + 0) * 2 + 0), v00, S[d]); S[d] = MFMA32(FR(OFF_KE, (d * 2 + 0) * 2 + 1), v01, S[d]);
            S[d] = MFMA32(FR(OFF_KE, (d * 2 + 1) * 2 + 0), v10, S[d]); S[d] = MFMA32(FR(OFF_KE, (d * 2 + 1) * 2 + 1), v11, S[d]);
            asm volatile("" ::: "memory");
        }
        O0 = MFMA32(v00, FA(0), O0); O0 = MFMA32(v01, FA(1), O0);
        O1 = MFMA32(v00, FA(2), O1); O1 = MFMA32(v01, FA(3), O1);
        O1 = MFMA32(v10, FA(4), O1); O1 = MFMA32(v11, FA(5), O1);
#undef FR
#undef FA
        { float q0 = 0.f, q1 = 0.f;
#pragma unroll
          for (int i = 0; i < 16; ++i) { q0 += O0[i] * O0[i]; q1 += O1[i] * O1[i]; }
          q0 += __shfl_xor(q0, 32); q1 += __shfl_xor(q1, 32);
          ((LAS float*)(lds + SC_SSX + (n & 1) * 1024))[w * 64 + lane] = h ? q1 : q0; }
        { bf16* y0 = Yb + (size_t)(n * 64) * D;
#pragma unroll
          for (int g4 = 0; g4 < 4; ++g4) { v2u a, bq; a.x = cvtpk(O0[4 * g4], O0[4 * g4 + 1]); a.y = cvtpk(O0[4 * g4 + 2], O0[4 * g4 + 3]); bq.x = cvtpk(O1[4 * g4], O1[4 * g4 + 1]); bq.y = cvtpk(O1[4 * g4 + 2], O1[4 * g4 + 3]);
              *(v2u*)(y0 + 8 * g4) = a; *(v2u*)(y0 + (size_t)32 * D + 8 * g4) = bq; } }
        P0 = unpack16(ua0, ua1); P1 = unpack16(ub0, ub1);
        asm volatile("s_waitcnt lgkmcnt(0)" ::: "memory"); SCAN_BAR();
    }
}
#define XB_TMO      128
#define XB_XCNT(j)  (256  + 64 * (j))
#define XB_XSUB(j)  (1280 + 64 * (j))
#define XB_XGEN(j)  (2304 + 64 * (j))
#define XB_TOP      3328
#define XB_TOPGEN   3392
#define XCD_BAR_WORDS 3456
#define XB_SPIN_CAP (1u << 18)

__device__ __forceinline__ unsigned xb_ld(unsigned* p)              { return __hip_atomic_load(p, __ATOMIC_RELAXED, __HIP_MEMORY_SCOPE_AGENT); }
__device__ __forceinline__ unsigned xb_add(unsigned* p, unsigned v) { return __hip_atomic_fetch_add(p, v, __ATOMIC_RELAXED, __HIP_MEMORY_SCOPE_AGENT); }
__device__ __forceinline__ unsigned xb_xcc_id() { return (unsigned)__builtin_amdgcn_s_getreg((3 << 11) | 20) & 0xFu; }
#define XB_SPIN(cond, bar) do { unsigned _sp = 0; while (cond) { __builtin_amdgcn_s_sleep(1); \
    if ((++_sp & 255u) == 0u) { if (xb_ld(&(bar)[XB_TMO])) break; if (_sp > XB_SPIN_CAP) { atomicAdd(&(bar)[XB_TMO], 1u); break; } } } } while (0)

struct XcdBarrier {
    unsigned* bar; unsigned x;
    volatile LAS unsigned* st;
};

__device__ __forceinline__ XcdBarrier xcd_barrier_post(unsigned* bar, volatile LAS unsigned* st) {
    XcdBarrier b; b.bar = bar; b.x = xb_xcc_id(); b.st = st;
    if (threadIdx.x == 0) (void)xb_add(&bar[XB_XCNT(b.x)], 1u);
    return b;
}
__device__ __forceinline__ void xcd_barrier_complete(unsigned* bar, unsigned x, unsigned& nloc, unsigned& nx) {
    const unsigned G = gridDim.x * gridDim.y * gridDim.z;
    unsigned sum, cnt, mine, sp = 0u;
    for (;;) {
        sum = 0u; cnt = 0u; mine = 0u;
#pragma unroll
        for (unsigned j = 0; j < 16; ++j) { const unsigned c = xb_ld(&bar[XB_XCNT(j)]); sum += c; cnt += (c > 0u) ? 1u : 0u; mine = (j == x) ? c : mine; }
        if (sum == G) break;
        __builtin_amdgcn_s_sleep(1);
        if ((++sp & 255u) == 0u) { if (xb_ld(&bar[XB_TMO])) break; if (sp > XB_SPIN_CAP) { atomicAdd(&bar[XB_TMO], 1u); break; } }
    }
    nloc = mine > 0u ? mine : 1u; nx = cnt > 0u ? cnt : 1u;
}

__device__ __forceinline__ void xcd_barrier(const XcdBarrier& b) {
    asm volatile("s_waitcnt vmcnt(0)" ::: "memory");
    __syncthreads();
    if (threadIdx.x == 0) {
        unsigned* bar = b.bar;
        __builtin_amdgcn_s_waitcnt(0);
        unsigned nloc = b.st[0], nx = b.st[1];
        if (nloc == 0u) { xcd_barrier_complete(bar, b.x, nloc, nx); b.st[0] = nloc; b.st[1] = nx; }
        const unsigned old = xb_add(&bar[XB_XSUB(b.x)], 1u);
        const unsigned gen = old / nloc;
        if (old + 1u == (gen + 1u) * nloc) {
            __builtin_amdgcn_fence(__ATOMIC_RELEASE, "agent");
            asm volatile("s_waitcnt vmcnt(0)" ::: "memory");
            const unsigned og = xb_add(&bar[XB_TOP], 1u);
            const unsigned tg = og / nx;
            if (og + 1u == (tg + 1u) * nx) xb_add(&bar[XB_TOPGEN], 1u);
            else XB_SPIN(xb_ld(&bar[XB_TOPGEN]) == tg, bar);
            __builtin_amdgcn_fence(__ATOMIC_ACQUIRE, "agent");
            xb_add(&bar[XB_XGEN(b.x)], 1u);
            asm volatile("s_waitcnt vmcnt(0)" ::: "memory");
        } else {
            XB_SPIN(xb_ld(&bar[XB_XGEN(b.x)]) == gen, bar);
            __builtin_amdgcn_fence(__ATOMIC_ACQUIRE, "agent");
            asm volatile("s_waitcnt vmcnt(0)" ::: "memory");
        }
    }
    __syncthreads();
}
constexpr int RING_BYTES = 131072;
constexpr int MISC_OFF = 161792;
constexpr int LDS_BYTES = 162816;
constexpr int CW_BAR = 4096;
constexpr size_t CTL_ZERO_BYTES = 1 * MiB;

#ifndef REP_EW
#define REP_EW 1
#endif
#ifndef REP_CHUNK
#define REP_CHUNK 1
#endif
#ifndef REP_SCAN
#define REP_SCAN 1
#endif
#ifndef REP_CONV
#define REP_CONV 1
#endif
#define GRID_BAR() xcd_barrier(bar)
#define WSB(off) ((bf16*)(wsp(T) + (off)))
#define OPQ(x) opq_s((int)(x))
DI int opq_s(int x) { asm volatile("" : "+s"(x)); return x; }
template <int l> DI void layer_body(PTab T, LAS unsigned char* lds, const XcdBarrier& bar) {
        for (int rep_ = 0; rep_ < REP_EW; ++rep_) {
            ph_rmsnorm_bf16(l == 0 ? inp(T, I_X) : outp(T), inp(T, I_NMW) + l * D, WSB(WS_H));
        }
        GRID_BAR();
        ph_ba(T, l);
        { pg8::Gemm g{WSB(WS_H), WSB(WS_WIN) + (size_t)l * NIN * D, M, NPROJ, D, D, D, 0};
          pg8::StaticOrder S; S.init(M, NPROJ, OPQ(gridDim.x), OPQ(blockIdx.x)); pg8::EpiBf16 E{WSB(WS_PROJ), NPROJ};
          pg8::gemm_phase<pg8::EpiBf16, pg8::StaticOrder, true, true>(lds, g, S, E); }
        GRID_BAR();
        for (int rep_ = 0; rep_ < REP_CHUNK; ++rep_) {
            ph_gdn_chunks(T, l, lds);
        }
        for (int rep_ = 0; rep_ < REP_EW; ++rep_) {
            ph_pooled(T);
        }
        GRID_BAR();
        if (blockIdx.x < BATCH * NH) { for (int rep_ = 0; rep_ < REP_SCAN; ++rep_) { if (rep_) __syncthreads(); ph_gdn_scan(T, lds, blockIdx.x); } }
        else { pg8::Gemm g{WSB(WS_POOLED), WSB(WS_WPL) + (size_t)l * D * 512, M, D, 512, D, 512, 2};
          pg8::StaticOrder S; S.init(M, D, OPQ(gridDim.x) - BATCH * NH, OPQ(blockIdx.x) - BATCH * NH); pg8::EpiBf16 E{WSB(WS_YB), D};
          pg8::gemm_phase<pg8::EpiBf16, pg8::StaticOrder, true, true>(lds, g, S, E); }
        GRID_BAR();
        for (int rep_ = 0; rep_ < REP_EW; ++rep_) {
            ph_mix(T, l);
        }
        GRID_BAR();
        { pg8::Gemm g{WSB(WS_MIXED), WSB(WS_WOUT) + (size_t)l * D * D, M, D, D, D, D, 0};
          pg8::StaticOrder S; S.init(M, D, OPQ(gridDim.x), OPQ(blockIdx.x)); pg8::EpiResF32 E{l == 0 ? inp(T, I_X) : outp(T), outp(T), D};
          pg8::gemm_phase<pg8::EpiResF32, pg8::StaticOrder, true, true>(lds, g, S, E); }
        GRID_BAR();
        for (int rep_ = 0; rep_ < REP_EW; ++rep_) {
            ph_rmsnorm_bf16(outp(T), inp(T, I_NFW) + l * D, WSB(WS_H));
        }
        GRID_BAR();
        { pg8::Gemm g{WSB(WS_H), WSB(WS_WUP) + (size_t)l * 2 * DFF * D, M, 2 * DFF, D, D, D, 0};
          pg8::StaticOrder S; S.init(M, 2 * DFF, OPQ(gridDim.x), OPQ(blockIdx.x));
          pg8::EpiGlu E{WSB(WS_BIG2), inp(T, I_CFW) + (size_t)l * 3 * DFF, inp(T, I_CFB) + (size_t)l * DFF, (float*)(wsp(T) + WS_EDGE), (LAS float*)(lds + RING_BYTES), DFF};
          pg8::gemm_phase<pg8::EpiGlu, pg8::StaticOrder, true, true>(lds, g, S, E); }
        GRID_BAR();
        ph_glu_fix(T, l);
        GRID_BAR();
        { pg8::Gemm g{WSB(WS_BIG2), WSB(WS_WDN) + (size_t)l * D * DFF, M, D, DFF, DFF, DFF, 0};
          pg8::StaticOrder S; S.init(M, D, OPQ(gridDim.x), OPQ(blockIdx.x)); pg8::EpiResF32 E{outp(T), outp(T), D};
          pg8::gemm_phase<pg8::EpiResF32, pg8::StaticOrder, true, true>(lds, g, S, E); }
        GRID_BAR();
}
static_assert(SC_END <= MISC_OFF && L_VEC + 5 * 256 <= MISC_OFF && RING_BYTES + 4096 <= MISC_OFF, "LDS map");
constexpr int TAB_OFF = MISC_OFF + 256;
__global__ void __launch_bounds__(NTHREADS, 2) mega_fwd(Ctx c) {
    extern __shared__ __attribute__((aligned(16))) unsigned char lds_raw[];
    LAS unsigned char* lds = (LAS unsigned char*)lds_raw;
    for (int u = threadIdx.x; u < (LDS_BYTES - MISC_OFF) / 4; u += NTHREADS) ((LAS unsigned*)(lds + MISC_OFF))[u] = 0u;
    __syncthreads();
    if (threadIdx.x < 16) ((LAS unsigned long long*)(lds + TAB_OFF))[threadIdx.x] = (unsigned long long)c.in[threadIdx.x];
    if (threadIdx.x == 16) ((LAS unsigned long long*)(lds + TAB_OFF))[16] = (unsigned long long)c.out;
    if (threadIdx.x == 17) ((LAS unsigned long long*)(lds + TAB_OFF))[17] = (unsigned long long)c.ws;
    __syncthreads();
    const PTab T = (PTab)(lds + TAB_OFF);
    XcdBarrier bar = xcd_barrier_post((unsigned*)(wsp(T) + WS_CTL) + CW_BAR, (volatile LAS unsigned*)(lds + MISC_OFF) + 8);

    for (int rep_ = 0; rep_ < REP_CONV; ++rep_) ph_convert(T, lds);
    GRID_BAR();
    layer_body<0>(T, lds, bar); layer_body<1>(T, lds, bar); layer_body<2>(T, lds, bar); layer_body<3>(T, lds, bar);
    const bool poison = __hip_atomic_load((unsigned*)(wsp(T) + WS_CTL) + CW_BAR + XB_TMO, __ATOMIC_RELAXED, __HIP_MEMORY_SCOPE_AGENT) != 0u;
    ph_rmsnorm_f32(outp(T), inp(T, I_NFIN), outp(T));
    if (poison) { asm volatile("s_waitcnt vmcnt(0)" ::: "memory"); float* X = outp(T); const float q = __builtin_nanf(""); for (size_t e = (size_t)blockIdx.x * NTHREADS + threadIdx.x; e < (size_t)M * D; e += (size_t)gridDim.x * NTHREADS) X[e] = q; }
#undef GRID_BAR
#undef WSB
}

extern "C" void kernel_launch(void* const* d_in, const int* in_sizes, int n_in, void* d_out, int out_size, void* d_ws, size_t ws_size, hipStream_t stream) {
    static int grid = 0;
    if (grid == 0) {
        if (n_in != 16 || out_size != M * D || ws_size < WS_END) { fprintf(stderr, "kernel_launch: unexpected shapes (n_in %d, out %d, ws %zu)\n", n_in, out_size, ws_size); grid = -1; return; }
        int dev = 0, cus = 0, per_cu = 0;
        if (hipGetDevice(&dev) != hipSuccess || hipDeviceGetAttribute(&cus, hipDeviceAttributeMultiprocessorCount, dev) != hipSuccess) { grid = -1; return; }
        if (hipFuncSetAttribute((const void*)mega_fwd, hipFuncAttributeMaxDynamicSharedMemorySize, LDS_BYTES) != hipSuccess) { fprintf(stderr, "kernel_launch: hipFuncSetAttribute failed\n"); grid = -1; return; }
        if (hipOccupancyMaxActiveBlocksPerMultiprocessor(&per_cu, (const void*)mega_fwd, NTHREADS, LDS_BYTES) != hipSuccess || per_cu < 1) fprintf(stderr, "kernel_launch: occupancy query says %d\n", per_cu);
        (void)hipGetLastError();
        grid = cus;
    }
    if (grid < 0) return;
    if (hipMemsetAsync((char*)d_ws + WS_CTL, 0, CTL_ZERO_BYTES, stream) != hipSuccess) return;
    Ctx c{};
    for (int i = 0; i < 16; ++i) c.in[i] = (const float*)d_in[i];
    c.out = (float*)d_out; c.ws = (unsigned char*)d_ws;
    hipLaunchKernelGGL(mega_fwd, dim3(grid), dim3(NTHREADS), LDS_BYTES, stream, c);
}
```

Before: 10.45 ms.

## Fuse gating into projection epilogues, overlap weight conversion, restructure scan and layouts

Reorders input-projection columns so the GEMM epilogue computes silu(z)*sigmoid(g_a) and drops one output slab. The pool GEMM epilogue now applies pool_scale and the sigmoid(g_b) gate. Weight conversion moves from a single upfront phase to per-layer slices run by idle workgroups during the scan, with software-pipelined loads and double-buffered weight storage. It also changes the residual epilogue load batching, rmsnorm vectorisation, scan MFMA scheduling and output staging, and workspace aliasing. This is a broad change with risk in the column permutation and aliasing correctness.

```diff
diff --git a/kernel.hip b/kernel.hip
--- a/kernel.hip
+++ b/kernel.hip
@@ -29,6 +29,10 @@
     __device__ __forceinline__ void a_ready(const Unit&) const {}
     __device__ __forceinline__ void done(const Unit&) const {}
 };
+struct StaticOrderIn : StaticOrder {
+    __host__ __device__ bool next(int i, Unit& u) const { const bool r = StaticOrder::next(i, u);
+        if (r) { const int s = u.pn; u.pn = s < 16 ? 24 + s : s < 24 ? 32 + s : s < 48 ? s - 24 : s - 8; } return r; }
+};
 
 __device__ __forceinline__ unsigned cvt_pk_bf16(float lo, float hi) { unsigned r; asm volatile("v_cvt_pk_bf16_f32 %0, %1, %2" : "=v"(r) : "v"(lo), "v"(hi)); return r; }
 typedef float f32x2 __attribute__((ext_vector_type(2)));
@@ -44,6 +48,61 @@
             for (int m = 0; m < 4; ++m) { bf16_t* rowp = O + (size_t)(row0 + ai * HALF + m * 16) * ldc + col0;
 #pragma unroll
                 for (int bj = 0; bj < 2; ++bj) { const f32x4 v0 = acc[ai][bj][m][0], v1 = acc[ai][bj][m][1];
+                    u32x4 w; w.x = cvt_pk_bf16(v0[0], v0[1]); w.y = cvt_pk_bf16(v0[2], v0[3]); w.z = cvt_pk_bf16(v1[0], v1[1]); w.w = cvt_pk_bf16(v1[2], v1[3]);
+                    *(u32x4*)(rowp + bj * HALF) = w; } }
+    }
+};
+struct EpiProj {
+    static constexpr bool PERM = true, AFTER_DRAIN = false;
+    bf16_t* O; int ldc;
+    __device__ __forceinline__ void operator()(const f32x4 (&acc)[2][2][4][2], const Unit& u, int wr, int wc, int fr, int fq) const {
+        const int row0 = u.pm * BM + wr * 64 + fr; const int lc = wc * 32 + 8 * fq;
+        if (u.pn >= 24 && u.pn < 40) {
+            const int col0 = 6144 + 128 * (u.pn - 24) + lc;
+#pragma unroll
+            for (int ai = 0; ai < 2; ++ai)
+#pragma unroll
+                for (int m = 0; m < 4; ++m) { u32x4 w;
+#pragma unroll
+                    for (int n = 0; n < 2; ++n) { const f32x4 z = acc[ai][0][m][n], g = acc[ai][1][m][n]; f32x4 r;
+#pragma unroll
+                        for (int e = 0; e < 4; ++e) r[e] = z[e] * __builtin_amdgcn_rcpf((1.0f + __builtin_amdgcn_exp2f(-1.4426950408889634f * z[e])) * (1.0f + __builtin_amdgcn_exp2f(-1.4426950408889634f * g[e])));
+                        const unsigned lo = cvt_pk_bf16(r[0], r[1]), hi = cvt_pk_bf16(r[2], r[3]); if (n == 0) { w.x = lo; w.y = hi; } else { w.z = lo; w.w = hi; } }
+                    *(u32x4*)(O + (size_t)(row0 + ai * HALF + m * 16) * ldc + col0) = w; }
+        } else {
+            const int col0 = (u.pn < 24 ? 256 * u.pn : 8192 + 256 * (u.pn - 40)) + lc;
+#pragma unroll
+            for (int ai = 0; ai < 2; ++ai)
+#pragma unroll
+                for (int m = 0; m < 4; ++m) { bf16_t* rowp = O + (size_t)(row0 + ai * HALF + m * 16) * ldc + col0;
+#pragma unroll
+                    for (int bj = 0; bj < 2; ++bj) { const f32x4 v0 = acc[ai][bj][m][0], v1 = acc[ai][bj][m][1];
+                        u32x4 w; w.x = cvt_pk_bf16(v0[0], v0[1]); w.y = cvt_pk_bf16(v0[2], v0[3]); w.z = cvt_pk_bf16(v1[0], v1[1]); w.w = cvt_pk_bf16(v1[2], v1[3]);
+                        *(u32x4*)(rowp + bj * HALF) = w; } }
+        }
+    }
+};
+struct EpiPool {
+    static constexpr bool PERM = true, AFTER_DRAIN = false;
+    bf16_t* O; int ldc; const float* scale; const bf16_t* gate; int ldg;
+    __device__ __forceinline__ void operator()(const f32x4 (&acc)[2][2][4][2], const Unit& u, int wr, int wc, int fr, int fq) const {
+        const int row0 = u.pm * BM + wr * 64 + fr; const int col0 = u.pn * BM + wc * 32 + 8 * fq;
+        f32x4 sc[2][2];
+#pragma unroll
+        for (int bj = 0; bj < 2; ++bj) { sc[bj][0] = *(const f32x4*)(scale + col0 + bj * HALF); sc[bj][1] = *(const f32x4*)(scale + col0 + bj * HALF + 4); }
+#pragma unroll
+        for (int ai = 0; ai < 2; ++ai)
+#pragma unroll
+            for (int m = 0; m < 4; ++m) { const size_t row = (size_t)(row0 + ai * HALF + m * 16); bf16_t* rowp = O + row * ldc + col0;
+                u32x4 gt[2];
+#pragma unroll
+                for (int bj = 0; bj < 2; ++bj) gt[bj] = *(const u32x4*)(gate + row * ldg + col0 + bj * HALF);
+#pragma unroll
+                for (int bj = 0; bj < 2; ++bj) { f32x4 v0 = acc[ai][bj][m][0] * sc[bj][0], v1 = acc[ai][bj][m][1] * sc[bj][1];
+#pragma unroll
+                    for (int e = 0; e < 2; ++e) { const float g0 = __uint_as_float(gt[bj][e] << 16), g1 = __uint_as_float(gt[bj][e] & 0xffff0000u), g2 = __uint_as_float(gt[bj][2 + e] << 16), g3 = __uint_as_float(gt[bj][2 + e] & 0xffff0000u);
+                        v0[2 * e] *= __builtin_amdgcn_rcpf(1.0f + __builtin_amdgcn_exp2f(-1.4426950408889634f * g0)); v0[2 * e + 1] *= __builtin_amdgcn_rcpf(1.0f + __builtin_amdgcn_exp2f(-1.4426950408889634f * g1));
+                        v1[2 * e] *= __builtin_amdgcn_rcpf(1.0f + __builtin_amdgcn_exp2f(-1.4426950408889634f * g2)); v1[2 * e + 1] *= __builtin_amdgcn_rcpf(1.0f + __builtin_amdgcn_exp2f(-1.4426950408889634f * g3)); }
                     u32x4 w; w.x = cvt_pk_bf16(v0[0], v0[1]); w.y = cvt_pk_bf16(v0[2], v0[3]); w.z = cvt_pk_bf16(v1[0], v1[1]); w.w = cvt_pk_bf16(v1[2], v1[3]);
                     *(u32x4*)(rowp + bj * HALF) = w; } }
     }
@@ -54,19 +113,21 @@
     __device__ __forceinline__ void operator()(const f32x4 (&acc)[2][2][4][2], const Unit& u, int wr, int wc, int fr, int fq) const {
         const int row0 = u.pm * BM + wr * 64 + fr, col0 = u.pn * BM + wc * 32 + 4 * fq;
 #pragma unroll
-        for (int ai = 0; ai < 2; ++ai)
+        for (int ai = 0; ai < 2; ++ai) {
+            f32x4 bs[4][2][2];
 #pragma unroll
             for (int m = 0; m < 4; ++m) { const size_t off = (size_t)(row0 + ai * HALF + m * 16) * ldc + col0;
-                f32x4 bs[2][2];
 #pragma unroll
                 for (int bj = 0; bj < 2; ++bj)
 #pragma unroll
-                    for (int n = 0; n < 2; ++n) bs[bj][n] = *(const f32x4*)(base + off + bj * HALF + n * 16);
+                    for (int n = 0; n < 2; ++n) bs[m][bj][n] = *(const f32x4*)(base + off + bj * HALF + n * 16); }
+#pragma unroll
+            for (int m = 0; m < 4; ++m) { const size_t off = (size_t)(row0 + ai * HALF + m * 16) * ldc + col0;
 #pragma unroll
                 for (int bj = 0; bj < 2; ++bj)
 #pragma unroll
-                    for (int n = 0; n < 2; ++n) *(f32x4*)(out + off + bj * HALF + n * 16) = bs[bj][n] + acc[ai][bj][m][n];
-                asm volatile("" ::: "memory"); }
+                    for (int n = 0; n < 2; ++n) *(f32x4*)(out + off + bj * HALF + n * 16) = bs[m][bj][n] + acc[ai][bj][m][n]; }
+            asm volatile("" ::: "memory"); }
     }
 };
 
@@ -259,8 +320,9 @@
 constexpr int D = 2048, BATCH = 4, SEQ = 4096, DEPTH = 4, NH = 16, HD = 128, DFF = 5632;
 constexpr int M = BATCH * SEQ;
 constexpr int NPROJ = 14336;
+constexpr int NPO = 12288;
 constexpr int NIN = 14368;
-constexpr int C_Q = 0, C_K = 2048, C_V = 4096, C_Z = 6144, C_P = 8192, C_GA = 10240, C_GB = 12288;
+constexpr int C_Q = 0, C_K = 2048, C_V = 4096, C_ZG = 6144, C_P = 8192, C_GB = 10240;
 constexpr float EPS = 1e-6f;
 constexpr int NWAVES = 8, NTHREADS = 512;
 
@@ -278,9 +340,9 @@
 constexpr size_t WS_PROJ = 598 * MiB;
 constexpr size_t WS_BIG2 = 1046 * MiB;
 constexpr size_t WS_O = 1430 * MiB;
-constexpr size_t WS_POOLED = 1558 * MiB;
+constexpr size_t WS_POOLED = WS_H;
 constexpr size_t WS_YB = 1622 * MiB;
-constexpr size_t WS_MIXED = 1686 * MiB;
+constexpr size_t WS_MIXED = WS_H;
 constexpr size_t WS_EDGE = 1750 * MiB;
 constexpr size_t WS_END = 1760 * MiB;
 static_assert(WS_WIN + (size_t)4 * NIN * D * 2 <= WS_WOUT && WS_WUP + (size_t)4 * 2 * DFF * D * 2 <= WS_WDN && WS_WDN + (size_t)4 * D * DFF * 2 <= WS_WPL, "ws map");
@@ -316,54 +378,72 @@
 DI float fsilu(float x) { return x * frcp(1.0f + fexp(-x)); }
 DI float gelu_erf(float x) { return 0.5f * x * (1.0f + erff(x * 0.70710678118654752f)); }
 
-DI void transpose_item(const float* W, int ldw, int src_col0, int k0, bf16* WT, int K, int dst_row0, LAS float* scr, int lane) {
-#pragma unroll 8
-    for (int i = 0; i < 32; ++i) { const int kk = 2 * i + (lane >> 5); scr[kk * 33 + (lane & 31)] = W[(size_t)(k0 + kk) * ldw + src_col0 + (lane & 31)]; }
-    asm volatile("s_waitcnt lgkmcnt(0)" ::: "memory");
-    const int c = lane & 7;
-#pragma unroll
-    for (int j = 0; j < 4; ++j) { const int n = (lane >> 3) + 8 * j; const LAS float* s = scr + (8 * c) * 33 + n;
-        v4u o; o.x = pk2(s[0 * 33], s[1 * 33]); o.y = pk2(s[2 * 33], s[3 * 33]); o.z = pk2(s[4 * 33], s[5 * 33]); o.w = pk2(s[6 * 33], s[7 * 33]);
-        *(v4u*)(WT + (size_t)(dst_row0 + n) * K + k0 + 8 * c) = o; }
-    asm volatile("s_waitcnt lgkmcnt(0)" ::: "memory");
-}
 constexpr int IT_IN = (D / 64) * (NIN / 32), IT_OUT = (D / 64) * (D / 32), IT_UP = (D / 64) * (2 * DFF / 32), IT_DN = (DFF / 64) * (D / 32), IT_PL = 4 * (512 / 64) * (512 / 32);
 constexpr int IT_LAYER = IT_IN + IT_OUT + IT_UP + IT_DN + IT_PL;
-DI void ph_convert(PTab T, LAS unsigned char* lds) {
-    const int tid = otid(), lane = tid & 63, wave = __builtin_amdgcn_readfirstlane(tid >> 6), gw = blockIdx.x * NWAVES + wave, ngw = gridDim.x * NWAVES; (void)lane; (void)gw; (void)ngw;
-    unsigned char* const ws = wsp(T); (void)ws;
+struct CvItem { const float* src; bf16* dst; int ldw, K; };
+DI CvItem cv_decode(PTab T, int it, int lane) {
+    unsigned char* const ws = wsp(T);
+    const int l = it / IT_LAYER; int r = it % IT_LAYER; CvItem c;
+    const float* W; int ldw, sc, k0, K, n0; bf16* WT;
+    if (r < IT_IN) { const int nblk = NIN / 32, kb = r / nblk, nb = r % nblk; n0 = 32 * nb; { const int pn = n0 >> 8, bj = (n0 >> 7) & 1, jj = n0 & 127;
+            sc = pn < 24 ? n0 : pn < 40 ? (bj ? 10272 : 6144) + 128 * (pn - 24) + jj : pn < 48 ? 8224 + (n0 - 40 * 256) : pn < 56 ? 12320 + (n0 - 48 * 256) : 8192 + (n0 - NPROJ); }
+        W = inp(T, I_WIN) + (size_t)l * D * NIN; ldw = NIN; k0 = 64 * kb; WT = (bf16*)(ws + WS_WIN) + (size_t)(l & 1) * NIN * D; K = D; }
+    else if ((r -= IT_IN) < IT_PL) { const int g = r / 128, rr = r % 128, kb = rr / 16, nb = rr % 16; sc = 32 * nb; n0 = g * 512 + 32 * nb;
+        W = inp(T, I_PW) + (size_t)(l * 4 + g) * 512 * 512; ldw = 512; k0 = 64 * kb; WT = (bf16*)(ws + WS_WPL) + (size_t)(l & 1) * D * 512; K = 512; }
+    else if ((r -= IT_PL) < IT_OUT) { const int nblk = D / 32, kb = r / nblk, nb = r % nblk; n0 = 32 * nb; sc = n0; W = inp(T, I_WOUT) + (size_t)l * D * D; ldw = D; k0 = 64 * kb; WT = (bf16*)(ws + WS_WOUT) + (size_t)(l & 1) * D * D; K = D; }
+    else if ((r -= IT_OUT) < IT_UP) { const int nblk = 2 * DFF / 32, kb = r / nblk, nb = r % nblk; n0 = 32 * nb; sc = ((n0 >> 7) & 1) * DFF + 128 * (n0 >> 8) + (n0 & 127);
+        W = inp(T, I_WUP) + (size_t)l * D * 2 * DFF; ldw = 2 * DFF; k0 = 64 * kb; WT = (bf16*)(ws + WS_WUP) + (size_t)(l & 1) * 2 * DFF * D; K = D; }
+    else { r -= IT_UP; const int nblk = D / 32, kb = r / nblk, nb = r % nblk; n0 = 32 * nb; sc = n0; W = inp(T, I_WDN) + (size_t)l * DFF * D; ldw = D; k0 = 64 * kb; WT = (bf16*)(ws + WS_WDN) + (size_t)(l & 1) * D * DFF; K = DFF; }
+    c.src = W + (size_t)(k0 + (lane >> 3)) * ldw + sc + 4 * (lane & 7); c.dst = WT + (size_t)n0 * K + k0; c.ldw = ldw; c.K = K; return c;
+}
+DI void cv_load(const CvItem& c, float (&v)[32]) {
+#pragma unroll
+    for (int i = 0; i < 8; ++i) { const f32x4 t = *(const f32x4*)(c.src + (size_t)(8 * i) * c.ldw); v[4 * i] = t.x; v[4 * i + 1] = t.y; v[4 * i + 2] = t.z; v[4 * i + 3] = t.w; }
+}
+DI void cv_store(const CvItem& c, const float (&v)[32], LAS float* scr, int lane) {
+#pragma unroll
+    for (int i = 0; i < 8; ++i)
+#pragma unroll
+        for (int e = 0; e < 4; ++e) scr[(8 * i + (lane >> 3)) * 33 + 4 * (lane & 7) + e] = v[4 * i + e];
+    asm volatile("s_waitcnt lgkmcnt(0)" ::: "memory");
+    const int cc = lane & 7;
+#pragma unroll
+    for (int j = 0; j < 4; ++j) { const int n = (lane >> 3) + 8 * j; const LAS float* s = scr + (8 * cc) * 33 + n;
+        v4u o; o.x = pk2(s[0 * 33], s[1 * 33]); o.y = pk2(s[2 * 33], s[3 * 33]); o.z = pk2(s[4 * 33], s[5 * 33]); o.w = pk2(s[6 * 33], s[7 * 33]);
+        *(v4u*)(c.dst + (size_t)n * c.K + 8 * cc) = o; }
+    asm volatile("s_waitcnt lgkmcnt(0)" ::: "memory");
+}
+constexpr int IT_FIRST = IT_IN + IT_PL;
+DI void ph_convert(PTab T, LAS unsigned char* lds, int base, int end, int wg0) {
+    const int tid = otid(), lane = tid & 63, wave = __builtin_amdgcn_readfirstlane(tid >> 6), gw = ((int)blockIdx.x - wg0) * NWAVES + wave, ngw = ((int)gridDim.x - wg0) * NWAVES;
     LAS float* scr = (LAS float*)(lds + wave * 16384);
-    for (int it = gw; it < DEPTH * IT_LAYER; it += ngw) {
-        const int l = it / IT_LAYER; int r = it % IT_LAYER;
-        if (r < IT_IN) { const int nblk = NIN / 32, kb = r / nblk, nb = r % nblk; const int n0 = 32 * nb;
-            const int sc = n0 < 8192 ? n0 : (n0 < NPROJ ? n0 + 32 : 8192 + (n0 - NPROJ));
-            transpose_item(inp(T, I_WIN) + (size_t)l * D * NIN, NIN, sc, 64 * kb, (bf16*)(ws + WS_WIN) + (size_t)l * NIN * D, D, n0, scr, lane); continue; }
-        r -= IT_IN;
-        if (r < IT_OUT) { const int nblk = D / 32, kb = r / nblk, nb = r % nblk;
-            transpose_item(inp(T, I_WOUT) + (size_t)l * D * D, D, 32 * nb, 64 * kb, (bf16*)(ws + WS_WOUT) + (size_t)l * D * D, D, 32 * nb, scr, lane); continue; }
-        r -= IT_OUT;
-        if (r < IT_UP) { const int nblk = 2 * DFF / 32, kb = r / nblk, nb = r % nblk;
-            const int n0 = 32 * nb, sc = ((n0 >> 7) & 1) * DFF + 128 * (n0 >> 8) + (n0 & 127);
-            transpose_item(inp(T, I_WUP) + (size_t)l * D * 2 * DFF, 2 * DFF, sc, 64 * kb, (bf16*)(ws + WS_WUP) + (size_t)l * 2 * DFF * D, D, n0, scr, lane); continue; }
-        r -= IT_UP;
-        if (r < IT_DN) { const int nblk = D / 32, kb = r / nblk, nb = r % nblk;
-            transpose_item(inp(T, I_WDN) + (size_t)l * DFF * D, D, 32 * nb, 64 * kb, (bf16*)(ws + WS_WDN) + (size_t)l * D * DFF, DFF, 32 * nb, scr, lane); continue; }
-        r -= IT_DN;
-        { const int g = r / 128, rr = r % 128, kb = rr / 16, nb = rr % 16;
-            transpose_item(inp(T, I_PW) + (size_t)(l * 4 + g) * 512 * 512, 512, 32 * nb, 64 * kb, (bf16*)(ws + WS_WPL) + (size_t)l * D * 512, 512, g * 512 + 32 * nb, scr, lane); }
+    float va[32], vb[32];
+    int it = base + gw; if (gw < 0 || it >= end) return;
+    CvItem ca = cv_decode(T, it, lane); cv_load(ca, va);
+    for (;;) {
+        const int itb = it + ngw; const bool hb = itb < end; CvItem cb = ca;
+        if (hb) { cb = cv_decode(T, itb, lane); cv_load(cb, vb); }
+        cv_store(ca, va, scr, lane);
+        if (!hb) break;
+        const int itc = itb + ngw; const bool hc = itc < end;
+        if (hc) { ca = cv_decode(T, itc, lane); cv_load(ca, va); }
+        cv_store(cb, vb, scr, lane);
+        if (!hc) break;
+        it = itc;
     }
 }
 
 DI void ph_rmsnorm_bf16(const float* x, const float* w, bf16* out) {
     const int tid = otid(), lane = tid & 63, wave = __builtin_amdgcn_readfirstlane(tid >> 6), gw = blockIdx.x * NWAVES + wave, ngw = gridDim.x * NWAVES;
     for (int m = gw; m < M; m += ngw) {
-        const f32x4* xr = (const f32x4*)(x + (size_t)m * D) + lane; f32x4 v[8]; float s = 0.f;
-#pragma unroll
-        for (int j = 0; j < 8; ++j) { v[j] = xr[64 * j]; s += (v[j].x * v[j].x + v[j].y * v[j].y) + (v[j].z * v[j].z + v[j].w * v[j].w); }
+        const f32x4* xr = (const f32x4*)(x + (size_t)m * D) + 2 * lane; f32x4 v[8]; float s = 0.f;
+#pragma unroll
+        for (int j = 0; j < 8; ++j) { v[j] = xr[128 * (j >> 1) + (j & 1)]; s += (v[j].x * v[j].x + v[j].y * v[j].y) + (v[j].z * v[j].z + v[j].w * v[j].w); }
         const float rstd = 1.0f / sqrtf(wave_sum(s) * (1.0f / D) + EPS);
-        v2u* o = (v2u*)(out + (size_t)m * D) + lane;
-#pragma unroll
-        for (int j = 0; j < 8; ++j) { const f32x4 ww = ((const f32x4*)w)[lane + 64 * j]; v2u p; p.x = pk2(v[j].x * rstd * ww.x, v[j].y * rstd * ww.y); p.y = pk2(v[j].z * rstd * ww.z, v[j].w * rstd * ww.w); o[64 * j] = p; }
+        v4u* o = (v4u*)(out + (size_t)m * D) + lane;
+#pragma unroll
+        for (int jj = 0; jj < 4; ++jj) { const f32x4 w0 = ((const f32x4*)w)[2 * lane + 128 * jj], w1 = ((const f32x4*)w)[2 * lane + 128 * jj + 1]; const f32x4 a = v[2 * jj], b = v[2 * jj + 1]; v4u p;
+            p.x = pk2(a.x * rstd * w0.x, a.y * rstd * w0.y); p.y = pk2(a.z * rstd * w0.z, a.w * rstd * w0.w); p.z = pk2(b.x * rstd * w1.x, b.y * rstd * w1.y); p.w = pk2(b.z * rstd * w1.z, b.w * rstd * w1.w); o[64 * jj] = p; }
     }
 }
 DI void ph_rmsnorm_f32(const float* x, const float* w, float* out) {
@@ -379,119 +459,79 @@
     }
 }
 
-DI void ph_ba(PTab T, int l) {
-    const int tid = otid(), lane = tid & 63, wave = __builtin_amdgcn_readfirstlane(tid >> 6), gw = blockIdx.x * NWAVES + wave, ngw = gridDim.x * NWAVES; (void)lane; (void)gw; (void)ngw;
-    unsigned char* const ws = wsp(T); (void)ws;
-    const bf16* H = (const bf16*)(ws + WS_H); const bf16* Wt = (const bf16*)(ws + WS_WIN) + ((size_t)l * NIN + NPROJ) * D; float* BA = (float*)(ws + WS_BA);
-    const int r = lane & 15, g = lane >> 4;
-    for (int wt = gw; wt < M / 16; wt += ngw) {
-        const bf16* ap = H + (size_t)(wt * 16 + r) * D + 8 * g; const bf16* b0p = Wt + (size_t)r * D + 8 * g; const bf16* b1p = Wt + (size_t)(16 + r) * D + 8 * g;
+DI void ph_ba(PTab T, int l, LAS unsigned char* lds) {
+    const int tid = otid(), lane = tid & 63, wave = __builtin_amdgcn_readfirstlane(tid >> 6);
+    unsigned char* const ws = wsp(T);
+    const bf16* H = (const bf16*)(ws + WS_H); const bf16* Wt = (const bf16*)(ws + WS_WIN) + ((size_t)(l & 1) * NIN + NPROJ) * D; float* BA = (float*)(ws + WS_BA);
+    const int r = lane & 15, g = lane >> 4, w4 = wave & 3, kh = wave >> 2;
+    LAS f32x4* xch = (LAS f32x4*)lds + (w4 * 64 + lane) * 2;
+    for (int wt = blockIdx.x * 4 + w4; wt < M / 16; wt += gridDim.x * 4) {
+        const bf16* ap = H + (size_t)(wt * 16 + r) * D + 8 * g + kh * (D / 2); const bf16* b0p = Wt + (size_t)r * D + 8 * g + kh * (D / 2); const bf16* b1p = Wt + (size_t)(16 + r) * D + 8 * g + kh * (D / 2);
         f32x4 acc0 = {0.f, 0.f, 0.f, 0.f}, acc1 = {0.f, 0.f, 0.f, 0.f};
-#pragma unroll 4
-        for (int k0 = 0; k0 < D; k0 += 32) { const bf16x8 a = *(const bf16x8*)(ap + k0), b0 = *(const bf16x8*)(b0p + k0), b1 = *(const bf16x8*)(b1p + k0);
-            acc0 = __builtin_amdgcn_mfma_f32_16x16x32_bf16(a, b0, acc0, 0, 0, 0); acc1 = __builtin_amdgcn_mfma_f32_16x16x32_bf16(a, b1, acc1, 0, 0, 0); }
-#pragma unroll
-        for (int j = 0; j < 4; ++j) { float* o = BA + (size_t)(wt * 16 + 4 * g + j) * 32; o[r] = acc0[j]; o[16 + r] = acc1[j]; }
-    }
-}
-
-DI void ph_qkvconv_naive(PTab T, int l) {
-    const int tid = otid(), lane = tid & 63, wave = __builtin_amdgcn_readfirstlane(tid >> 6), gw = blockIdx.x * NWAVES + wave, ngw = gridDim.x * NWAVES; (void)lane; (void)gw; (void)ngw;
-    unsigned char* const ws = wsp(T); (void)ws;
-    const bf16* P = (const bf16*)(ws + WS_PROJ); const float* cw = inp(T, I_CQW) + (size_t)l * 4 * 3 * D;
-    float* QN = (float*)(ws + WS_BIG2); float* KN = QN + (size_t)M * D; float* VN = KN + (size_t)M * D;
-    for (int task = gw; task < M * NH; task += ngw) {
-        const int m = task >> 4, hh = task & 15, t = m & (SEQ - 1);
-#pragma unroll
-        for (int sec = 0; sec < 3; ++sec) {
-            const int col = sec * D + hh * HD + 2 * lane; float a0 = 0.f, a1 = 0.f;
-#pragma unroll
-            for (int j = 0; j < 4; ++j) { const int tt = t - 3 + j; if (tt >= 0) { const unsigned w = *(const unsigned*)(P + (size_t)(m - 3 + j) * NPROJ + col);
-                    a0 += cw[(size_t)j * 3 * D + col] * lo16(w); a1 += cw[(size_t)j * 3 * D + col + 1] * hi16(w); } }
-            a0 = siluf_(a0); a1 = siluf_(a1);
-            float* dst = (sec == 0 ? QN : sec == 1 ? KN : VN) + (size_t)m * D + hh * HD + 2 * lane;
-            if (sec < 2) { const float ss = wave_sum(a0 * a0 + a1 * a1); float sc = 1.0f / sqrtf(ss + EPS); if (sec == 0) sc *= 0.08838834764831845f; a0 *= sc; a1 *= sc; }
-            dst[0] = a0; dst[1] = a1;
-        }
-        if (lane == 0) { const float* ba = (const float*)(ws + WS_BA) + (size_t)m * 32;
-            ((float*)(ws + WS_BETA))[(size_t)m * 16 + hh] = sigmoidf_(ba[hh]);
-            ((float*)(ws + WS_G))[(size_t)m * 16 + hh] = -expf(inp(T, I_ALOG)[l * NH + hh]) * softplusf_(ba[16 + hh] + inp(T, I_DTB)[l * NH + hh]); }
-    }
-}
-DI void ph_gdn_naive(PTab T, LAS unsigned char* lds) {
-    const int tid = otid(), unit0 = blockIdx.x, nunits_stride = gridDim.x;
-    unsigned char* const ws = wsp(T);
-    const float* QN = (const float*)(ws + WS_BIG2); const float* KN = QN + (size_t)M * D; const float* VN = KN + (size_t)M * D;
-    const float* BETA = (const float*)(ws + WS_BETA); const float* G = (const float*)(ws + WS_G); float* O = (float*)(ws + WS_O);
-    constexpr int TB = 16;
-    LAS float* kl = (LAS float*)lds;
-    LAS float* ql = kl + TB * 144;
-    LAS float* vl = ql + TB * 144;
-    LAS float* bl = vl + TB * 128;
-    const int j = tid >> 2, p = tid & 3;
-    for (int u = unit0; u < BATCH * NH; u += nunits_stride) {
-        const int b = u >> 4, hh = u & 15; float S[32];
-#pragma unroll
-        for (int i = 0; i < 32; ++i) S[i] = 0.f;
-        for (int t0 = 0; t0 < SEQ; t0 += TB) {
-            __syncthreads();
-            for (int e = tid; e < TB * 128; e += NTHREADS) { const int tt = e >> 7, cc = e & 127; const size_t gi = (size_t)(b * SEQ + t0 + tt) * D + hh * HD + cc;
-                kl[tt * 144 + (cc >> 5) * 36 + (cc & 31)] = KN[gi]; ql[tt * 144 + (cc >> 5) * 36 + (cc & 31)] = QN[gi]; vl[tt * 128 + cc] = VN[gi]; }
-            if (tid < TB) { const size_t gi = (size_t)(b * SEQ + t0 + tid) * 16 + hh; bl[tid * 2] = BETA[gi]; bl[tid * 2 + 1] = expf(G[gi]); }
-            __syncthreads();
-            for (int tt = 0; tt < TB; ++tt) {
-                const float beta = bl[tt * 2], a = bl[tt * 2 + 1]; const LAS float* kp = kl + tt * 144 + p * 36; const LAS float* qp = ql + tt * 144 + p * 36;
-                float kk[32]; float d = 0.f;
-#pragma unroll
-                for (int i = 0; i < 32; ++i) { kk[i] = kp[i]; d += S[i] * kk[i]; }
-                d += __shfl_xor(d, 1); d += __shfl_xor(d, 2);
-                const float vn = beta * (vl[tt * 128 + j] - a * d); float oo = 0.f;
-#pragma unroll
-                for (int i = 0; i < 32; ++i) { S[i] = a * S[i] + kk[i] * vn; oo += S[i] * qp[i]; }
-                oo += __shfl_xor(oo, 1); oo += __shfl_xor(oo, 2);
-                if (p == 0) O[(size_t)(b * SEQ + t0 + tt) * D + hh * HD + j] = oo;
-            }
-        }
-    }
-}
+        bf16x8 xa[8], xb[8], xc[8], ya[8], yb[8], yc[8];
+#define BA_LD(A_, B_, C_, k1) do { _Pragma("unroll") for (int i = 0; i < 8; ++i) { A_[i] = *(const bf16x8*)(ap + (k1) + 32 * i); B_[i] = *(const bf16x8*)(b0p + (k1) + 32 * i); C_[i] = *(const bf16x8*)(b1p + (k1) + 32 * i); } } while (0)
+#define BA_MM(A_, B_, C_) do { _Pragma("unroll") for (int i = 0; i < 8; ++i) { acc0 = __builtin_amdgcn_mfma_f32_16x16x32_bf16(A_[i], B_[i], acc0, 0, 0, 0); acc1 = __builtin_amdgcn_mfma_f32_16x16x32_bf16(A_[i], C_[i], acc1, 0, 0, 0); } } while (0)
+        BA_LD(xa, xb, xc, 0); BA_LD(ya, yb, yc, 256);
+        BA_MM(xa, xb, xc); __builtin_amdgcn_sched_barrier(0); BA_LD(xa, xb, xc, 512); __builtin_amdgcn_sched_barrier(0);
+        BA_MM(ya, yb, yc); __builtin_amdgcn_sched_barrier(0); BA_LD(ya, yb, yc, 768); __builtin_amdgcn_sched_barrier(0);
+        BA_MM(xa, xb, xc); BA_MM(ya, yb, yc);
+#undef BA_LD
+#undef BA_MM
+        if (kh) { xch[0] = acc0; xch[1] = acc1; }
+        __syncthreads();
+        if (!kh) { acc0 += xch[0]; acc1 += xch[1];
+#pragma unroll
+            for (int j = 0; j < 4; ++j) { float* o = BA + (size_t)(wt * 16 + 4 * g + j) * 32; o[r] = acc0[j]; o[16 + r] = acc1[j]; } }
+        __syncthreads();
+    }
+}
+
 template <int WIN> DI void pooled_run(const bf16* P, bf16* PO, int m0, int col) {
-    float r0[WIN], r1[WIN], s0 = 0.f, s1 = 0.f; const int t0 = m0 & (SEQ - 1);
-#pragma unroll
-    for (int j = 0; j < WIN; ++j) { const unsigned w = (t0 - WIN + j >= 0) ? *(const unsigned*)(P + (size_t)(m0 - WIN + j) * NPROJ + col) : 0u; r0[j] = lo16(w); r1[j] = hi16(w); s0 += r0[j]; s1 += r1[j]; }
-    for (int base = 0; base < 128; base += WIN) {
-        unsigned w[WIN];
-#pragma unroll
-        for (int j = 0; j < WIN; ++j) w[j] = *(const unsigned*)(P + (size_t)(m0 + base + j) * NPROJ + col);
-#pragma unroll
-        for (int j = 0; j < WIN; ++j) { const float x0 = lo16(w[j]), x1 = hi16(w[j]); s0 += x0 - r0[j]; s1 += x1 - r1[j]; r0[j] = x0; r1[j] = x1;
-            const int t = t0 + base + j; const float inv = frcp((float)((t + 1) < WIN ? (t + 1) : WIN));
-            *(unsigned*)(PO + (size_t)(m0 + base + j) * D + col) = pk2(s0 * inv - x0, s1 * inv - x1); }
+    constexpr int B = 8;
+    float s[8]; const int t0 = m0 & (SEQ - 1);
+#pragma unroll
+    for (int e = 0; e < 8; ++e) s[e] = 0.f;
+    { v4u w[WIN];
+#pragma unroll
+      for (int j = 0; j < WIN; ++j) w[j] = (t0 - WIN + j >= 0) ? *(const v4u*)(P + (size_t)(m0 - WIN + j) * NPO + col) : (v4u){0u, 0u, 0u, 0u};
+#pragma unroll
+      for (int j = 0; j < WIN; ++j)
+#pragma unroll
+          for (int e = 0; e < 4; ++e) { s[2 * e] += lo16(w[j][e]); s[2 * e + 1] += hi16(w[j][e]); } }
+    for (int base = 0; base < 32; base += B) {
+        v4u xn[B], xo[B];
+#pragma unroll
+        for (int j = 0; j < B; ++j) xn[j] = *(const v4u*)(P + (size_t)(m0 + base + j) * NPO + col);
+#pragma unroll
+        for (int j = 0; j < B; ++j) xo[j] = (t0 + base + j - WIN >= 0) ? *(const v4u*)(P + (size_t)(m0 + base + j - WIN) * NPO + col) : (v4u){0u, 0u, 0u, 0u};
+#pragma unroll
+        for (int j = 0; j < B; ++j) { const int t = t0 + base + j; const float inv = frcp((float)((t + 1) < WIN ? (t + 1) : WIN)); v4u o;
+#pragma unroll
+            for (int e = 0; e < 4; ++e) { const float x0 = lo16(xn[j][e]), x1 = hi16(xn[j][e]); s[2 * e] += x0 - lo16(xo[j][e]); s[2 * e + 1] += x1 - hi16(xo[j][e]); o[e] = pk2(s[2 * e] * inv - x0, s[2 * e + 1] * inv - x1); }
+            *(v4u*)(PO + (size_t)(m0 + base + j) * D + col) = o; }
     }
 }
 DI void ph_pooled(PTab T) {
     unsigned char* const ws = wsp(T); const bf16* P = (const bf16*)(ws + WS_PROJ) + C_P; bf16* PO = (bf16*)(ws + WS_POOLED);
     const int tid = otid();
-    for (int e = blockIdx.x * NTHREADS + tid; e < (M / 128) * (D / 2); e += gridDim.x * NTHREADS) {
-        const int c2 = e & 1023, rb = e >> 10, col = 2 * c2, gi = c2 >> 8, m0 = rb * 128;
+    for (int e = blockIdx.x * NTHREADS + tid; e < (M / 32) * (D / 8); e += gridDim.x * NTHREADS) {
+        const int c8 = e & 255, rb = e >> 8, col = 8 * c8, gi = c8 >> 6, m0 = rb * 32;
         if (gi == 0) pooled_run<2>(P, PO, m0, col); else if (gi == 1) pooled_run<4>(P, PO, m0, col); else if (gi == 2) pooled_run<8>(P, PO, m0, col); else pooled_run<16>(P, PO, m0, col);
     }
 }
 DI void ph_mix(PTab T, int l) {
     const int tid = otid(); unsigned char* const ws = wsp(T);
     const bf16* P = (const bf16*)(ws + WS_PROJ); const bf16* Y = (const bf16*)(ws + WS_O); const float* SSO = (const float*)(ws + WS_G); const bf16* YB = (const bf16*)(ws + WS_YB); bf16* MX = (bf16*)(ws + WS_MIXED);
-    const float* gnw = inp(T, I_GNW) + l * HD; const float* ps = inp(T, I_PS) + l * D;
+    const float* gnw = inp(T, I_GNW) + l * HD;
     for (int e = blockIdx.x * NTHREADS + tid; e < M * (D / 8); e += gridDim.x * NTHREADS) {
         const int m = e >> 8, cb = e & 255, col = 8 * cb, hh = cb >> 4;
-        const v4u o = *(const v4u*)(Y + (size_t)m * D + col), z = *(const v4u*)(P + (size_t)m * NPROJ + C_Z + col), ga = *(const v4u*)(P + (size_t)m * NPROJ + C_GA + col),
-                  gb = *(const v4u*)(P + (size_t)m * NPROJ + C_GB + col), yb = *(const v4u*)(YB + (size_t)m * D + col);
+        const v4u o = *(const v4u*)(Y + (size_t)m * D + col), zg = *(const v4u*)(P + (size_t)m * NPO + C_ZG + col), yb = *(const v4u*)(YB + (size_t)m * D + col);
         const float rstd = frsq(SSO[(size_t)m * 16 + hh] * (1.0f / HD) + EPS);
-        const f32x4 g0 = *(const f32x4*)(gnw + (col & 127)), g1 = *(const f32x4*)(gnw + (col & 127) + 4), s0 = *(const f32x4*)(ps + col), s1 = *(const f32x4*)(ps + col + 4);
+        const f32x4 g0 = *(const f32x4*)(gnw + (col & 127)) * rstd, g1 = *(const f32x4*)(gnw + (col & 127) + 4) * rstd;
         v4u r;
 #pragma unroll
-        for (int i = 0; i < 4; ++i) { const float gl = (i < 2) ? g0[2 * i] : g1[2 * i - 4], gh = (i < 2) ? g0[2 * i + 1] : g1[2 * i - 3], sl = (i < 2) ? s0[2 * i] : s1[2 * i - 4], sh = (i < 2) ? s0[2 * i + 1] : s1[2 * i - 3];
-            const float a = fsigmoid(lo16(ga[i])) * (lo16(o[i]) * rstd * gl * fsilu(lo16(z[i]))) + fsigmoid(lo16(gb[i])) * lo16(yb[i]) * sl;
-            const float c = fsigmoid(hi16(ga[i])) * (hi16(o[i]) * rstd * gh * fsilu(hi16(z[i]))) + fsigmoid(hi16(gb[i])) * hi16(yb[i]) * sh;
-            r[i] = pk2(a, c); }
+        for (int i = 0; i < 4; ++i) { const float gl = (i < 2) ? g0[2 * i] : g1[2 * i - 4], gh = (i < 2) ? g0[2 * i + 1] : g1[2 * i - 3];
+            r[i] = pk2(lo16(zg[i]) * (lo16(o[i]) * gl) + lo16(yb[i]), hi16(zg[i]) * (hi16(o[i]) * gh) + hi16(yb[i])); }
         *(v4u*)(MX + (size_t)m * D + col) = r;
     }
 }
@@ -529,15 +569,15 @@
 static_assert(L_VEC + 5 * 256 <= 161792, "chunk-local LDS map");
 
 #define LDS_BAR() do { asm volatile("s_waitcnt lgkmcnt(0)" ::: "memory"); __builtin_amdgcn_s_barrier(); asm volatile("" ::: "memory"); } while (0)
-struct ChunkIn { unsigned raw[3][11]; float b_raw, a_raw; };
+struct ChunkIn { v4u raw[3][5]; float b_raw, a_raw; };
 DI void gdn_chunk_load(PTab T, int unit, ChunkIn& in, int lane, int w) {
     unsigned char* const ws = wsp(T);
-    const int bh = unit >> 6, n = unit & 63, b = bh >> 4, hh = bh & 15, m0 = b * SEQ + n * 64;
-    const bf16* P = (const bf16*)(ws + WS_PROJ) + (size_t)hh * HD + 2 * lane;
+    const int bh = unit >> 6, n = unit & 63, b = bh >> 4, hh = bh & 15, m0 = b * SEQ + n * 64, q4 = lane >> 4;
+    const bf16* P = (const bf16*)(ws + WS_PROJ) + (size_t)hh * HD + 8 * (lane & 15);
 #pragma unroll
     for (int sec = 0; sec < 3; ++sec)
 #pragma unroll
-        for (int i = 0; i < 11; ++i) { const int rr = 8 * w - 3 + i; in.raw[sec][i] = (n * 64 + rr >= 0) ? *(const unsigned*)(P + (size_t)(m0 + rr) * NPROJ + sec * D) : 0u; }
+        for (int i = 0; i < 5; ++i) { const int rr = 8 * w + 2 * q4 - 3 + i; in.raw[sec][i] = (n * 64 + rr >= 0) ? *(const v4u*)(P + (size_t)(m0 + rr) * NPO + sec * D) : (v4u){0u, 0u, 0u, 0u}; }
     if (w == 0) { const float* ba = (const float*)(ws + WS_BA) + (size_t)(m0 + lane) * 32; in.b_raw = ba[hh]; in.a_raw = ba[16 + hh]; } else { in.b_raw = 0.f; in.a_raw = 0.f; }
 }
 DI void gdn_chunk_unit(PTab T, int l, LAS unsigned char* lds, int unit, int next_unit, ChunkIn& in) {
@@ -549,30 +589,52 @@
     LAS float* VG = (LAS float*)(lds + L_VEC); LAS float* VBETA = VG + 64; LAS float* VEG = VG + 128; LAS float* VEKE = VG + 192; LAS float* VBEG = VG + 256;
     unsigned char* const ub = ws + WS_BIG2 + (size_t)unit * UNIT_BYTES;
     {
-        const float* cw = inp(T, I_CQW) + (size_t)l * 4 * 3 * D + hh * HD + 2 * lane;
+        const int q4 = lane >> 4, c8 = 8 * (lane & 15);
+        const float* cw = inp(T, I_CQW) + (size_t)l * 4 * 3 * D + hh * HD + c8;
 #pragma unroll
         for (int sec = 0; sec < 3; ++sec) {
-            float w0[4], w1[4];
-#pragma unroll
-            for (int j = 0; j < 4; ++j) { w0[j] = cw[(size_t)j * 3 * D + sec * D]; w1[j] = cw[(size_t)j * 3 * D + sec * D + 1]; }
-            LAS float* dst = (sec == 0 ? QN : sec == 1 ? KN : VN) + 2 * lane;
-#pragma unroll
-            for (int r = 0; r < 8; ++r) {
-                float a0 = 0.f, a1 = 0.f;
-#pragma unroll
-                for (int j = 0; j < 4; ++j) { a0 += w0[j] * lo16(in.raw[sec][r + j]); a1 += w1[j] * hi16(in.raw[sec][r + j]); }
-                a0 = fsilu(a0); a1 = fsilu(a1);
-                if (sec < 2) { const float ss = wave_sum(a0 * a0 + a1 * a1); float sc = frsq(ss + EPS); if (sec == 0) sc *= 0.08838834764831845f; a0 *= sc; a1 *= sc; }
-                *(LAS f32x2_t*)(dst + (8 * w + r) * QS) = (f32x2_t){a0, a1};
+            f32x4 wa[4], wb[4];
+#pragma unroll
+            for (int j = 0; j < 4; ++j) { wa[j] = *(const f32x4*)(cw + (size_t)j * 3 * D + sec * D); wb[j] = *(const f32x4*)(cw + (size_t)j * 3 * D + sec * D + 4); }
+            LAS float* dst = (sec == 0 ? QN : sec == 1 ? KN : VN) + c8;
+            float a[2][8];
+#pragma unroll
+            for (int r = 0; r < 2; ++r) { float x[8];
+#pragma unroll
+                for (int e = 0; e < 8; ++e) x[e] = 0.f;
+#pragma unroll
+                for (int j = 0; j < 4; ++j) { const v4u rw = in.raw[sec][r + j];
+#pragma unroll
+                    for (int e = 0; e < 4; ++e) { const float wl = (e < 2) ? wa[j][2 * e] : wb[j][2 * e - 4], wh = (e < 2) ? wa[j][2 * e + 1] : wb[j][2 * e - 3]; x[2 * e] += wl * lo16(rw[e]); x[2 * e + 1] += wh * hi16(rw[e]); } }
+#pragma unroll
+                for (int e = 0; e < 8; ++e) a[r][e] = fsilu(x[e]); }
+            if (sec < 2) {
+                float ss[2];
+#pragma unroll
+                for (int r = 0; r < 2; ++r) { ss[r] = 0.f;
+#pragma unroll
+                    for (int e = 0; e < 8; ++e) ss[r] += a[r][e] * a[r][e]; }
+#pragma unroll
+                for (int o = 1; o < 16; o <<= 1)
+#pragma unroll
+                    for (int r = 0; r < 2; ++r) ss[r] += __shfl_xor(ss[r], o);
+#pragma unroll
+                for (int r = 0; r < 2; ++r) { float sc = frsq(ss[r] + EPS); if (sec == 0) sc *= 0.08838834764831845f;
+#pragma unroll
+                    for (int e = 0; e < 8; ++e) a[r][e] *= sc; }
             }
+#pragma unroll
+            for (int r = 0; r < 2; ++r) { LAS float* d = dst + (8 * w + 2 * q4 + r) * QS; *(LAS f32x4*)d = (f32x4){a[r][0], a[r][1], a[r][2], a[r][3]}; *(LAS f32x4*)(d + 4) = (f32x4){a[r][4], a[r][5], a[r][6], a[r][7]}; }
         }
         if (w == 0) {
-            const float beta = sigmoidf_(in.b_raw); const float g = -expf(inp(T, I_ALOG)[l * NH + hh]) * softplusf_(in.a_raw + inp(T, I_DTB)[l * NH + hh]);
+            const float beta = fsigmoid(in.b_raw); const float sx = in.a_raw + inp(T, I_DTB)[l * NH + hh], se = fexp(-fabsf(sx));
+            const float sp = fmaxf(sx, 0.f) + (se < 1e-3f ? se * (1.0f - 0.5f * se) : __builtin_amdgcn_logf(1.0f + se) * 0.6931471805599453f);
+            const float g = -fexp(inp(T, I_ALOG)[l * NH + hh]) * sp;
             float G = g;
 #pragma unroll
             for (int o = 1; o < 64; o <<= 1) { const float t = __shfl_up(G, o); if (lane >= o) G += t; }
-            const float G63 = __shfl(G, 63); const float eg = expf(G);
-            VG[lane] = G; VBETA[lane] = beta; VEG[lane] = eg; VEKE[lane] = expf(G63 - G); VBEG[lane] = beta * eg;
+            const float G63 = __shfl(G, 63); const float eg = fexp(G);
+            VG[lane] = G; VBETA[lane] = beta; VEG[lane] = eg; VEKE[lane] = fexp(G63 - G); VBEG[lane] = beta * eg;
             if (lane == 63) ((float*)(ws + WS_BETA))[unit] = eg;
         }
         if (next_unit >= 0) gdn_chunk_load(T, next_unit, in, lane, w);
@@ -591,18 +653,33 @@
     }
     LDS_BAR();
     if (w == 0) {
-        const int blk = h; const LAS float* Lp = LM + (32 * blk) * LS + 32 * blk; float t[32];
-#pragma unroll
-        for (int ii = 0; ii < 32; ++ii) {
-            float a = (c == ii) ? 1.f : 0.f;
-#pragma unroll
-            for (int j4 = 0; j4 < (ii + 3) / 4; ++j4) { const f32x4 lv = *(const LAS f32x4*)(Lp + ii * LS + 4 * j4);
-#pragma unroll
-                for (int q = 0; q < 4; ++q) if (4 * j4 + q < ii) a -= lv[q] * t[4 * j4 + q]; }
-            t[ii] = a;
+        { const int blk = lane >> 4, cc = lane & 15; const LAS float* Lp = LM + (16 * blk) * LS + 16 * blk; float t[16];
+#pragma unroll
+          for (int ii = 0; ii < 16; ++ii) {
+              float a = (cc == ii) ? 1.f : 0.f;
+#pragma unroll
+              for (int j4 = 0; j4 < (ii + 3) / 4; ++j4) { const f32x4 lv = *(const LAS f32x4*)(Lp + ii * LS + 4 * j4);
+#pragma unroll
+                  for (int q = 0; q < 4; ++q) if (4 * j4 + q < ii) a -= lv[q] * t[4 * j4 + q]; }
+              t[ii] = a;
+          }
+#pragma unroll
+          for (int ii = 0; ii < 16; ++ii) TM[(16 * blk + ii) * LS + 16 * blk + cc] = t[ii];
+          if (!(blk & 1)) {
+#pragma unroll
+              for (int ii = 0; ii < 16; ++ii) TM[(16 * blk + ii) * LS + 16 * blk + 16 + cc] = 0.f; }
         }
-#pragma unroll
-        for (int ii = 0; ii < 32; ++ii) TM[(32 * blk + ii) * LS + 32 * blk + c] = t[ii];
+        asm volatile("s_waitcnt lgkmcnt(0)" ::: "memory");
+        { const int p = c >> 4, r15 = c & 15, ro = p ? 48 : 16, co = p ? 32 : 0;
+          const f32x16 x1 = MFMA32(frag_row(LM + (ro + r15) * LS + co + 8 * h), frag_col(TM + (co + 8 * h) * LS + co + r15, LS), zero16());
+          const LAS float* tp = TM + (ro + r15) * LS + ro + 4 * h; const f32x4 a = *(const LAS f32x4*)tp, bq = *(const LAS f32x4*)(tp + 8);
+          const bf16x8 xb0 = PACK_STEP(x1, 0), xb1 = PACK_STEP(x1, 1);
+          const f32x16 y1 = MFMA32(mk8(a.x, a.y, a.z, a.w, bq.x, bq.y, bq.z, bq.w), p ? xb1 : xb0, zero16());
+#pragma unroll
+          for (int g4 = 0; g4 < 2; ++g4)
+#pragma unroll
+              for (int q = 0; q < 4; ++q) { const int rr = 8 * g4 + 4 * h + q; TM[(ro + rr) * LS + co + r15] = -(p ? y1[8 + 4 * g4 + q] : y1[4 * g4 + q]); }
+        }
         asm volatile("s_waitcnt lgkmcnt(0)" ::: "memory");
         f32x16 x = zero16();
 #pragma unroll
@@ -665,12 +742,15 @@
 }
 DI void ph_gdn_chunks(PTab T, int l, LAS unsigned char* lds) {
     const int per = NUNITS / gridDim.x, u0 = blockIdx.x * per, u1 = (blockIdx.x == gridDim.x - 1) ? NUNITS : u0 + per;
+    const bool strided = ((int)gridDim.x * 16 == NUNITS); const int cnt = strided ? 16 : u1 - u0, ub0 = ((int)blockIdx.x >> 2) * 64 + ((int)blockIdx.x & 3);
     const int tid = otid(), lane = tid & 63, w = __builtin_amdgcn_readfirstlane(tid >> 6);
-    ChunkIn in; if (u0 < u1) gdn_chunk_load(T, u0, in, lane, w);
-    for (int unit = u0; unit < u1; ++unit) gdn_chunk_unit(T, l, lds, unit, unit + 1 < u1 ? unit + 1 : -1, in);
-}
-
-constexpr int SC_ATT = 3 * MAIN_BYTES, SC_SSX = SC_ATT + 2 * ATT_BYTES, SC_END = SC_SSX + 2048;
+#define CH_UNIT(i) (strided ? ub0 + 4 * (15 - (i)) : u0 + (i))
+    ChunkIn in; if (cnt > 0) gdn_chunk_load(T, CH_UNIT(0), in, lane, w);
+    for (int i = 0; i < cnt; ++i) gdn_chunk_unit(T, l, lds, CH_UNIT(i), i + 1 < cnt ? CH_UNIT(i + 1) : -1, in);
+#undef CH_UNIT
+}
+
+constexpr int A_BYTES = 49152, B_BYTES = 22528, SC_A = 0, SC_B = 2 * A_BYTES, SC_OST = SC_B + 2 * B_BYTES, OST_STRIDE = 272, SC_SSX = SC_OST + 64 * OST_STRIDE, SC_END = SC_SSX + 2048;
 #define SCAN_BAR() do { asm volatile("" ::: "memory"); __builtin_amdgcn_s_barrier(); asm volatile("" ::: "memory"); } while (0)
 DI f32x16 unpack16(const bf16x8 a, const bf16x8 b) {
     const v4u ua = __builtin_bit_cast(v4u, a), ub = __builtin_bit_cast(v4u, b); f32x16 r;
@@ -685,77 +765,97 @@
     const int b = bh >> 4, hh = bh & 15;
     if (w >= 4) {
         const int lw = w - 4;
-        float* const sso = (float*)(ws + WS_G) + (size_t)(b * SEQ) * 16 + hh;
-#define DMA_MAIN(nn) do { const unsigned char* src_ = gb + (size_t)(nn) * UNIT_BYTES; LAS unsigned char* dst_ = lds + ((nn) % 3) * MAIN_BYTES; \
-        _Pragma("unroll") for (int f_ = 0; f_ < 12; ++f_) __builtin_amdgcn_global_load_lds((const unsigned*)(src_ + (lw + 4 * f_) * 1024 + lane * 16), (LAS unsigned*)(dst_ + (lw + 4 * f_) * 1024), 16, 0, 0); } while (0)
-#define DMA_ATT(nn) do { const unsigned char* src_ = gb + (size_t)(nn) * UNIT_BYTES + OFF_ATT; LAS unsigned char* dst_ = lds + SC_ATT + ((nn) & 1) * ATT_BYTES; \
-        for (int f_ = lw; f_ < 6; f_ += 4) __builtin_amdgcn_global_load_lds((const unsigned*)(src_ + f_ * 1024 + lane * 16), (LAS unsigned*)(dst_ + f_ * 1024), 16, 0, 0); } while (0)
-        DMA_ATT(0); DMA_MAIN(0); DMA_MAIN(1);
-        asm volatile("s_waitcnt vmcnt(12)" ::: "memory"); SCAN_BAR();
+        float* const sso = (float*)(ws + WS_G) + (size_t)(b * SEQ + 16 * lw + (lane & 15)) * 16 + hh;
+        bf16* const yrow = (bf16*)(ws + WS_O) + (size_t)(b * SEQ + 16 * lw + (lane >> 4)) * D + hh * HD + 8 * (lane & 15);
+#define DMA_A(nn) do { const unsigned char* src_ = gb + (size_t)(nn) * UNIT_BYTES; LAS unsigned char* dst_ = lds + SC_A + ((nn) & 1) * A_BYTES; \
+        _Pragma("unroll") for (int f_ = 0; f_ < 8; ++f_) __builtin_amdgcn_global_load_lds((const unsigned*)(src_ + (lw + 4 * f_) * 1024 + lane * 16), (LAS unsigned*)(dst_ + (lw + 4 * f_) * 1024), 16, 0, 0); \
+        _Pragma("unroll") for (int f_ = 0; f_ < 4; ++f_) __builtin_amdgcn_global_load_lds((const unsigned*)(src_ + OFF_U + (lw + 4 * f_) * 1024 + lane * 16), (LAS unsigned*)(dst_ + 32768 + (lw + 4 * f_) * 1024), 16, 0, 0); } while (0)
+#define DMA_B(nn) do { const unsigned char* src_ = gb + (size_t)(nn) * UNIT_BYTES; LAS unsigned char* dst_ = lds + SC_B + ((nn) & 1) * B_BYTES; const int fa_ = (lw + 4 < 6) ? lw + 4 : lw; \
+        _Pragma("unroll") for (int f_ = 0; f_ < 4; ++f_) __builtin_amdgcn_global_load_lds((const unsigned*)(src_ + OFF_KE + (lw + 4 * f_) * 1024 + lane * 16), (LAS unsigned*)(dst_ + (lw + 4 * f_) * 1024), 16, 0, 0); \
+        __builtin_amdgcn_global_load_lds((const unsigned*)(src_ + OFF_ATT + lw * 1024 + lane * 16), (LAS unsigned*)(dst_ + 16384 + lw * 1024), 16, 0, 0); \
+        __builtin_amdgcn_global_load_lds((const unsigned*)(src_ + OFF_ATT + fa_ * 1024 + lane * 16), (LAS unsigned*)(dst_ + 16384 + fa_ * 1024), 16, 0, 0); } while (0)
+        DMA_A(0); DMA_B(0); DMA_A(1);
+        asm volatile("s_waitcnt vmcnt(12) lgkmcnt(0)" ::: "memory"); SCAN_BAR();
         for (int n = 0; n < 64; ++n) {
-            if (n + 1 < 64) DMA_ATT(n + 1);
-            if (n + 2 < 64) { DMA_MAIN(n + 2); }
-            if (n > 0 && lw == 0) {
-                const LAS float* sx = (const LAS float*)(lds + SC_SSX + ((n - 1) & 1) * 1024);
-                sso[(size_t)((n - 1) * 64 + lane) * 16] = (sx[lane] + sx[64 + lane]) + (sx[128 + lane] + sx[192 + lane]);
+            v4u orow[4]; float ssq = 0.f;
+            if (n > 0) {
+#pragma unroll
+                for (int i = 0; i < 4; ++i) orow[i] = *(const LAS v4u*)(lds + SC_OST + (16 * lw + 4 * i + (lane >> 4)) * OST_STRIDE + 16 * (lane & 15));
+                const LAS float* sx = (const LAS float*)(lds + SC_SSX + ((n - 1) & 1) * 1024) + 16 * lw + (lane & 15); ssq = (sx[0] + sx[64]) + (sx[128] + sx[192]);
             }
-            if (n + 2 < 64) asm volatile("s_waitcnt vmcnt(12) lgkmcnt(0)" ::: "memory"); else asm volatile("s_waitcnt vmcnt(0) lgkmcnt(0)" ::: "memory");
+            if (n + 1 < 64) DMA_B(n + 1);
+            if (n > 0) {
+                bf16* yr = yrow + (size_t)((n - 1) * 64) * D;
+#pragma unroll
+                for (int i = 0; i < 4; ++i) *(v4u*)(yr + (size_t)(4 * i) * D) = orow[i];
+                if (lane < 16) sso[(size_t)((n - 1) * 64) * 16] = ssq;
+            }
+            if (n >= 2 && n + 1 < 64) asm volatile("s_waitcnt vmcnt(28) lgkmcnt(0)" ::: "memory"); else asm volatile("s_waitcnt vmcnt(0) lgkmcnt(0)" ::: "memory");
+            SCAN_BAR();
+            if (n + 2 < 64) DMA_A(n + 2);
+            if (n >= 1 && n + 2 < 64) asm volatile("s_waitcnt vmcnt(23)" ::: "memory"); else asm volatile("s_waitcnt vmcnt(0)" ::: "memory");
             SCAN_BAR();
         }
-        if (lw == 0) { const LAS float* sx = (const LAS float*)(lds + SC_SSX + (63 & 1) * 1024); sso[(size_t)(63 * 64 + lane) * 16] = (sx[lane] + sx[64 + lane]) + (sx[128 + lane] + sx[192 + lane]); }
-#undef DMA_MAIN
-#undef DMA_ATT
+        {
+            v4u orow[4];
+#pragma unroll
+            for (int i = 0; i < 4; ++i) orow[i] = *(const LAS v4u*)(lds + SC_OST + (16 * lw + 4 * i + (lane >> 4)) * OST_STRIDE + 16 * (lane & 15));
+            bf16* yr = yrow + (size_t)(63 * 64) * D;
+#pragma unroll
+            for (int i = 0; i < 4; ++i) *(v4u*)(yr + (size_t)(4 * i) * D) = orow[i];
+            const LAS float* sx = (const LAS float*)(lds + SC_SSX + (63 & 1) * 1024) + 16 * lw + (lane & 15);
+            if (lane < 16) sso[(size_t)(63 * 64) * 16] = (sx[0] + sx[64]) + (sx[128] + sx[192]);
+        }
+#undef DMA_A
+#undef DMA_B
         return;
     }
     const float decv = ((const float*)(ws + WS_BETA))[bh * 64 + lane];
-    bf16* const Yb = (bf16*)(ws + WS_O) + (size_t)(b * SEQ + c) * D + hh * HD + 32 * w + 4 * h;
-    const unsigned char* const ubase = gb + OFF_U + (w * 2) * 1024 + lane * 16;
-    f32x16 S[4], P0, P1;
+    f32x16 S[4];
 #pragma unroll
     for (int d = 0; d < 4; ++d) S[d] = zero16();
-    { const bf16x8 a0 = *(const bf16x8*)(ubase), a1 = *(const bf16x8*)(ubase + 1024), b0 = *(const bf16x8*)(ubase + 8192), b1 = *(const bf16x8*)(ubase + 8192 + 1024);
-      P0 = unpack16(a0, a1); P1 = unpack16(b0, b1); }
-    asm volatile("s_waitcnt vmcnt(0)" ::: "memory"); SCAN_BAR();
+    asm volatile("s_waitcnt vmcnt(0) lgkmcnt(0)" ::: "memory"); SCAN_BAR();
     for (int n = 0; n < 64; ++n) {
-        const LAS unsigned char* buf = lds + (n % 3) * MAIN_BYTES; const LAS unsigned char* abuf = lds + SC_ATT + (n & 1) * ATT_BYTES;
+        const LAS unsigned char* buf = lds + SC_A + (n & 1) * A_BYTES; const LAS unsigned char* bbuf = lds + SC_B + (n & 1) * B_BYTES; const LAS unsigned char* ubuf = buf + 32768 + (w * 2) * 1024 + lane * 16;
         const float dec0 = __shfl(decv, n);
-        const int nn = (n + 1 < 64) ? n + 1 : n;
-        const bf16x8 ua0 = *(const bf16x8*)(ubase + (size_t)nn * UNIT_BYTES), ua1 = *(const bf16x8*)(ubase + (size_t)nn * UNIT_BYTES + 1024),
-                     ub0 = *(const bf16x8*)(ubase + (size_t)nn * UNIT_BYTES + 8192), ub1 = *(const bf16x8*)(ubase + (size_t)nn * UNIT_BYTES + 8192 + 1024);
+        f32x16 P0 = unpack16(*(const LAS bf16x8*)(ubuf), *(const LAS bf16x8*)(ubuf + 1024)), P1 = unpack16(*(const LAS bf16x8*)(ubuf + 8192), *(const LAS bf16x8*)(ubuf + 8192 + 1024));
         f32x16 O0 = zero16(), O1 = zero16();
 #define FR(off, idx) (*(const LAS bf16x8*)(buf + (off) + (idx) * 1024 + lane * 16))
-#define FA(idx) (*(const LAS bf16x8*)(abuf + (idx) * 1024 + lane * 16))
-#pragma unroll
-        for (int d = 0; d < 4; ++d)
-#pragma unroll
-            for (int s = 0; s < 2; ++s) { const bf16x8 sb = PACK_STEP(S[d], s);
-                P0 = MFMA32(FR(OFF_WT, (d * 2 + 0) * 2 + s), sb, P0); P1 = MFMA32(FR(OFF_WT, (d * 2 + 1) * 2 + s), sb, P1);
-                O0 = MFMA32(sb, FR(OFF_QDT, (d * 2 + 0) * 2 + s), O0); O1 = MFMA32(sb, FR(OFF_QDT, (d * 2 + 1) * 2 + s), O1); asm volatile("" ::: "memory"); }
+#define FB(off, idx) (*(const LAS bf16x8*)(bbuf + (off) + (idx) * 1024 + lane * 16))
+        bf16x8 fa[4], fb[4];
+#define LDPO(dst, t) do { (dst)[0] = FR(0, (((t) >> 1) * 2 + 0) * 2 + ((t) & 1)); (dst)[1] = FR(0, (((t) >> 1) * 2 + 1) * 2 + ((t) & 1)); \
+                          (dst)[2] = FR(16384, (((t) >> 1) * 2 + 0) * 2 + ((t) & 1)); (dst)[3] = FR(16384, (((t) >> 1) * 2 + 1) * 2 + ((t) & 1)); __builtin_amdgcn_sched_barrier(0); } while (0)
+#define MMPO(src, t) do { const bf16x8 sb = PACK_STEP(S[(t) >> 1], (t) & 1); P0 = MFMA32((src)[0], sb, P0); P1 = MFMA32((src)[1], sb, P1); O0 = MFMA32(sb, (src)[2], O0); O1 = MFMA32(sb, (src)[3], O1); __builtin_amdgcn_sched_barrier(0); } while (0)
+        LDPO(fa, 0);
+        LDPO(fb, 1); MMPO(fa, 0); LDPO(fa, 2); MMPO(fb, 1); LDPO(fb, 3); MMPO(fa, 2); LDPO(fa, 4); MMPO(fb, 3);
+        LDPO(fb, 5); MMPO(fa, 4); LDPO(fa, 6); MMPO(fb, 5); LDPO(fb, 7); MMPO(fa, 6); MMPO(fb, 7);
         float dec = dec0; asm volatile("" : "+v"(dec) : "v"(P0[15]), "v"(P1[15]));
         const bf16x8 v00 = PACK_STEP(P0, 0), v01 = PACK_STEP(P0, 1), v10 = PACK_STEP(P1, 0), v11 = PACK_STEP(P1, 1);
-#pragma unroll
-        for (int d = 0; d < 4; ++d) {
-#pragma unroll
-            for (int i = 0; i < 16; ++i) S[d][i] *= dec;
-            S[d] = MFMA32(FR(OFF_KE, (d * 2 + 0) * 2 + 0), v00, S[d]); S[d] = MFMA32(FR(OFF_KE, (d * 2 + 0) * 2 + 1), v01, S[d]);
-            S[d] = MFMA32(FR(OFF_KE, (d * 2 + 1) * 2 + 0), v10, S[d]); S[d] = MFMA32(FR(OFF_KE, (d * 2 + 1) * 2 + 1), v11, S[d]);
-            asm volatile("" ::: "memory");
-        }
-        O0 = MFMA32(v00, FA(0), O0); O0 = MFMA32(v01, FA(1), O0);
-        O1 = MFMA32(v00, FA(2), O1); O1 = MFMA32(v01, FA(3), O1);
-        O1 = MFMA32(v10, FA(4), O1); O1 = MFMA32(v11, FA(5), O1);
+        asm volatile("s_waitcnt lgkmcnt(0)" ::: "memory"); SCAN_BAR();
+#define LDKE(dst, d) do { (dst)[0] = FB(0, ((d) * 2 + 0) * 2 + 0); (dst)[1] = FB(0, ((d) * 2 + 0) * 2 + 1); (dst)[2] = FB(0, ((d) * 2 + 1) * 2 + 0); (dst)[3] = FB(0, ((d) * 2 + 1) * 2 + 1); __builtin_amdgcn_sched_barrier(0); } while (0)
+#define MMKE(src, d) do { _Pragma("unroll") for (int i_ = 0; i_ < 16; ++i_) S[d][i_] *= dec; \
+        S[d] = MFMA32((src)[0], v00, S[d]); S[d] = MFMA32((src)[1], v01, S[d]); S[d] = MFMA32((src)[2], v10, S[d]); S[d] = MFMA32((src)[3], v11, S[d]); __builtin_amdgcn_sched_barrier(0); } while (0)
+        LDKE(fa, 0);
+        LDKE(fb, 1); MMKE(fa, 0); LDKE(fa, 2); MMKE(fb, 1); LDKE(fb, 3); MMKE(fa, 2);
+        const bf16x8 at0 = FB(16384, 0), at1 = FB(16384, 1), at2 = FB(16384, 2), at3 = FB(16384, 3), at4 = FB(16384, 4), at5 = FB(16384, 5); __builtin_amdgcn_sched_barrier(0); MMKE(fb, 3);
+        O0 = MFMA32(v00, at0, O0); O0 = MFMA32(v01, at1, O0);
+        O1 = MFMA32(v00, at2, O1); O1 = MFMA32(v01, at3, O1);
+        O1 = MFMA32(v10, at4, O1); O1 = MFMA32(v11, at5, O1);
+#undef LDPO
+#undef MMPO
+#undef LDKE
+#undef MMKE
 #undef FR
-#undef FA
+#undef FB
         { float q0 = 0.f, q1 = 0.f;
 #pragma unroll
           for (int i = 0; i < 16; ++i) { q0 += O0[i] * O0[i]; q1 += O1[i] * O1[i]; }
           q0 += __shfl_xor(q0, 32); q1 += __shfl_xor(q1, 32);
           ((LAS float*)(lds + SC_SSX + (n & 1) * 1024))[w * 64 + lane] = h ? q1 : q0; }
-        { bf16* y0 = Yb + (size_t)(n * 64) * D;
+        { LAS unsigned char* ot = lds + SC_OST + c * OST_STRIDE + (32 * w + 4 * h) * 2;
 #pragma unroll
           for (int g4 = 0; g4 < 4; ++g4) { v2u a, bq; a.x = cvtpk(O0[4 * g4], O0[4 * g4 + 1]); a.y = cvtpk(O0[4 * g4 + 2], O0[4 * g4 + 3]); bq.x = cvtpk(O1[4 * g4], O1[4 * g4 + 1]); bq.y = cvtpk(O1[4 * g4 + 2], O1[4 * g4 + 3]);
-              *(v2u*)(y0 + 8 * g4) = a; *(v2u*)(y0 + (size_t)32 * D + 8 * g4) = bq; } }
-        P0 = unpack16(ua0, ua1); P1 = unpack16(ub0, ub1);
+              *(LAS v2u*)(ot + 16 * g4) = a; *(LAS v2u*)(ot + 32 * OST_STRIDE + 16 * g4) = bq; } }
         asm volatile("s_waitcnt lgkmcnt(0)" ::: "memory"); SCAN_BAR();
     }
 }
@@ -827,69 +927,48 @@
     __syncthreads();
 }
 constexpr int RING_BYTES = 131072;
-constexpr int MISC_OFF = 161792;
-constexpr int LDS_BYTES = 162816;
+constexpr int MISC_OFF = 162880;
+constexpr int LDS_BYTES = 163840;
 constexpr int CW_BAR = 4096;
 constexpr size_t CTL_ZERO_BYTES = 1 * MiB;
 
-#ifndef REP_EW
-#define REP_EW 1
-#endif
-#ifndef REP_CHUNK
-#define REP_CHUNK 1
-#endif
-#ifndef REP_SCAN
-#define REP_SCAN 1
-#endif
-#ifndef REP_CONV
-#define REP_CONV 1
-#endif
 #define GRID_BAR() xcd_barrier(bar)
 #define WSB(off) ((bf16*)(wsp(T) + (off)))
 #define OPQ(x) opq_s((int)(x))
 DI int opq_s(int x) { asm volatile("" : "+s"(x)); return x; }
 template <int l> DI void layer_body(PTab T, LAS unsigned char* lds, const XcdBarrier& bar) {
-        for (int rep_ = 0; rep_ < REP_EW; ++rep_) {
-            ph_rmsnorm_bf16(l == 0 ? inp(T, I_X) : outp(T), inp(T, I_NMW) + l * D, WSB(WS_H));
-        }
+        ph_rmsnorm_bf16(l == 0 ? inp(T, I_X) : outp(T), inp(T, I_NMW) + l * D, WSB(WS_H));
         GRID_BAR();
-        ph_ba(T, l);
-        { pg8::Gemm g{WSB(WS_H), WSB(WS_WIN) + (size_t)l * NIN * D, M, NPROJ, D, D, D, 0};
-          pg8::StaticOrder S; S.init(M, NPROJ, OPQ(gridDim.x), OPQ(blockIdx.x)); pg8::EpiBf16 E{WSB(WS_PROJ), NPROJ};
-          pg8::gemm_phase<pg8::EpiBf16, pg8::StaticOrder, true, true>(lds, g, S, E); }
+        ph_ba(T, l, lds);
+        { pg8::Gemm g{WSB(WS_H), WSB(WS_WIN) + (size_t)(l & 1) * NIN * D, M, NPROJ, D, D, D, 0};
+          pg8::StaticOrderIn S; S.init(M, NPROJ, OPQ(gridDim.x), OPQ(blockIdx.x)); pg8::EpiProj E{WSB(WS_PROJ), NPO};
+          pg8::gemm_phase<pg8::EpiProj, pg8::StaticOrderIn, true, true>(lds, g, S, E); }
         GRID_BAR();
-        for (int rep_ = 0; rep_ < REP_CHUNK; ++rep_) {
-            ph_gdn_chunks(T, l, lds);
-        }
-        for (int rep_ = 0; rep_ < REP_EW; ++rep_) {
-            ph_pooled(T);
-        }
+        ph_pooled(T);
+        ph_gdn_chunks(T, l, lds);
         GRID_BAR();
-        if (blockIdx.x < BATCH * NH) { for (int rep_ = 0; rep_ < REP_SCAN; ++rep_) { if (rep_) __syncthreads(); ph_gdn_scan(T, lds, blockIdx.x); } }
-        else { pg8::Gemm g{WSB(WS_POOLED), WSB(WS_WPL) + (size_t)l * D * 512, M, D, 512, D, 512, 2};
-          pg8::StaticOrder S; S.init(M, D, OPQ(gridDim.x) - BATCH * NH, OPQ(blockIdx.x) - BATCH * NH); pg8::EpiBf16 E{WSB(WS_YB), D};
-          pg8::gemm_phase<pg8::EpiBf16, pg8::StaticOrder, true, true>(lds, g, S, E); }
+        if (blockIdx.x < BATCH * NH) ph_gdn_scan(T, lds, blockIdx.x);
+        else { pg8::Gemm g{WSB(WS_POOLED), WSB(WS_WPL) + (size_t)(l & 1) * D * 512, M, D, 512, D, 512, 2};
+          pg8::StaticOrder S; S.init(M, D, OPQ(gridDim.x) - BATCH * NH, OPQ(blockIdx.x) - BATCH * NH); pg8::EpiPool E{WSB(WS_YB), D, inp(T, I_PS) + l * D, WSB(WS_PROJ) + C_GB, NPO};
+          pg8::gemm_phase<pg8::EpiPool, pg8::StaticOrder, true, true>(lds, g, S, E);
+          __syncthreads(); ph_convert(T, lds, l * IT_LAYER + IT_FIRST, l + 1 < DEPTH ? (l + 1) * IT_LAYER + IT_FIRST : DEPTH * IT_LAYER, BATCH * NH); }
         GRID_BAR();
-        for (int rep_ = 0; rep_ < REP_EW; ++rep_) {
-            ph_mix(T, l);
-        }
+        ph_mix(T, l);
         GRID_BAR();
-        { pg8::Gemm g{WSB(WS_MIXED), WSB(WS_WOUT) + (size_t)l * D * D, M, D, D, D, D, 0};
+        { pg8::Gemm g{WSB(WS_MIXED), WSB(WS_WOUT) + (size_t)(l & 1) * D * D, M, D, D, D, D, 0};
           pg8::StaticOrder S; S.init(M, D, OPQ(gridDim.x), OPQ(blockIdx.x)); pg8::EpiResF32 E{l == 0 ? inp(T, I_X) : outp(T), outp(T), D};
           pg8::gemm_phase<pg8::EpiResF32, pg8::StaticOrder, true, true>(lds, g, S, E); }
         GRID_BAR();
-        for (int rep_ = 0; rep_ < REP_EW; ++rep_) {
-            ph_rmsnorm_bf16(outp(T), inp(T, I_NFW) + l * D, WSB(WS_H));
-        }
+        ph_rmsnorm_bf16(outp(T), inp(T, I_NFW) + l * D, WSB(WS_H));
         GRID_BAR();
-        { pg8::Gemm g{WSB(WS_H), WSB(WS_WUP) + (size_t)l * 2 * DFF * D, M, 2 * DFF, D, D, D, 0};
+        { pg8::Gemm g{WSB(WS_H), WSB(WS_WUP) + (size_t)(l & 1) * 2 * DFF * D, M, 2 * DFF, D, D, D, 0};
           pg8::StaticOrder S; S.init(M, 2 * DFF, OPQ(gridDim.x), OPQ(blockIdx.x));
           pg8::EpiGlu E{WSB(WS_BIG2), inp(T, I_CFW) + (size_t)l * 3 * DFF, inp(T, I_CFB) + (size_t)l * DFF, (float*)(wsp(T) + WS_EDGE), (LAS float*)(lds + RING_BYTES), DFF};
           pg8::gemm_phase<pg8::EpiGlu, pg8::StaticOrder, true, true>(lds, g, S, E); }
         GRID_BAR();
         ph_glu_fix(T, l);
         GRID_BAR();
-        { pg8::Gemm g{WSB(WS_BIG2), WSB(WS_WDN) + (size_t)l * D * DFF, M, D, DFF, DFF, DFF, 0};
+        { pg8::Gemm g{WSB(WS_BIG2), WSB(WS_WDN) + (size_t)(l & 1) * D * DFF, M, D, DFF, DFF, DFF, 0};
           pg8::StaticOrder S; S.init(M, D, OPQ(gridDim.x), OPQ(blockIdx.x)); pg8::EpiResF32 E{outp(T), outp(T), D};
           pg8::gemm_phase<pg8::EpiResF32, pg8::StaticOrder, true, true>(lds, g, S, E); }
         GRID_BAR();
@@ -908,7 +987,7 @@
     const PTab T = (PTab)(lds + TAB_OFF);
     XcdBarrier bar = xcd_barrier_post((unsigned*)(wsp(T) + WS_CTL) + CW_BAR, (volatile LAS unsigned*)(lds + MISC_OFF) + 8);
 
-    for (int rep_ = 0; rep_ < REP_CONV; ++rep_) ph_convert(T, lds);
+    ph_convert(T, lds, 0, IT_FIRST, 0);
     GRID_BAR();
     layer_body<0>(T, lds, bar); layer_body<1>(T, lds, bar); layer_body<2>(T, lds, bar); layer_body<3>(T, lds, bar);
     const bool poison = __hip_atomic_load((unsigned*)(wsp(T) + WS_CTL) + CW_BAR + XB_TMO, __ATOMIC_RELAXED, __HIP_MEMORY_SCOPE_AGENT) != 0u;
```

New measurement: 9.916 ms (median of 2 runs). 1.05x faster.
